# Kernel optimization log

Hardware: AMD Instinct MI355X
Metric: run time of the kernel (lower is better)

The kernel has to match this reference:

```python
"""Hybrid parallel-head-group trunk for a latent diffusion / flow-matching generator.

Inputs:
  x      (BATCH, SEQ, D_MODEL)     noisy latent tokens, raster order over a grid of width GRID_W
  c      (BATCH, D_MODEL)          per-sample conditioning (timestep + pooled condition)
  ctx    (BATCH, CTX_LEN, D_MODEL) context prefix tokens (no grid)
  c_ctx  (D_MODEL,)                learned conditioning vector used for context tokens
  per-layer weights stacked on a leading DEPTH axis
Output:
  (BATCH, SEQ, D_MODEL) latent stream after DEPTH layers.

Each layer: sandwich-RMSNorm adaLN mixer sub-layer whose mixing width is split into three
parallel head groups (bidirectional chunked GLA | 2-D DFT Fourier mixing | centred conv +
bidirectional RG-LRU) sharing one input projection and one output projection, then a
sandwich-RMSNorm adaLN SwiGLU FFN. Context tokens use the same weights and read only context;
latent tokens read the context through the final context scan states of GLA and RG-LRU.
"""
import jax
import jax.numpy as jnp
from jax import lax

D_MODEL = 1024
BATCH = 8
SEQ = 4096
DEPTH = 4

GRID_W = 64
CTX_LEN = 256
EPS = 1e-6

GLA_HEADS = 4
GLA_DK = 64
GLA_DV = 128
GLA_QK = GLA_HEADS * GLA_DK
GLA_V = GLA_HEADS * GLA_DV
GLA_RANK = 16
GLA_TAU = 16.0
GLA_CHUNK = 64

FNET_GROUPS = 4
FNET_GD = 64
FNET_W = FNET_GROUPS * FNET_GD

RG_HEADS = 4
RG_HD = 64
RG_W = RG_HEADS * RG_HD
RG_C = 8.0
CONV_W = 4
CONV_LEFT = 1

MIX_W = GLA_V + FNET_W + RG_W
D_FF = -(-8 * D_MODEL // (3 * 256)) * 256

OFF_K = GLA_QK
OFF_V = OFF_K + GLA_QK
OFF_DEC = OFF_V + GLA_V
OFF_OG = OFF_DEC + 2 * GLA_RANK
OFF_F = OFF_OG + GLA_V
OFF_RX = OFF_F + FNET_W
OFF_RG = OFF_RX + RG_W
N_IN = OFF_RG + RG_W
IN_SPLITS = (OFF_K, OFF_V, OFF_DEC, OFF_OG, OFF_F, OFF_RX, OFF_RG)


def rmsnorm(x, g):
    xf = x.astype(jnp.float32)
    y = xf * lax.rsqrt(jnp.mean(xf * xf, axis=-1, keepdims=True) + EPS)
    return (y * g.astype(jnp.float32)).astype(x.dtype)


def modulate(h, shift, scale):
    return h * (1 + scale) + shift


def rev(t):
    return jnp.flip(t, axis=1)


def swiglu(h, w_gate, w_up, w_down):
    return (jax.nn.silu(h @ w_gate) * (h @ w_up)) @ w_down


def gla_prepare(z_q, z_k, z_v, z_dec, w_dec, b_dec):
    B, T, _ = z_q.shape
    f32 = jnp.float32
    q = z_q.astype(f32).reshape(B, T, GLA_HEADS, GLA_DK) * (GLA_DK ** -0.5)
    k = z_k.astype(f32).reshape(B, T, GLA_HEADS, GLA_DK)
    v = z_v.astype(f32).reshape(B, T, GLA_HEADS, GLA_DV)
    lr = z_dec.astype(f32).reshape(B, T, 2, GLA_RANK)
    logit = jnp.einsum('btdr,drk->btdk', lr, w_dec.astype(f32)) + b_dec.astype(f32)
    log_a = (jax.nn.log_sigmoid(logit) / GLA_TAU).reshape(B, T, 2, GLA_HEADS, GLA_DK)
    return q, k, v, log_a[:, :, 0], log_a[:, :, 1]


def gla_scan(q, k, v, log_a, s0):
    B, T, H, _ = q.shape
    N = T // GLA_CHUNK

    def chunks(t):
        return t.reshape(B, N, GLA_CHUNK, H, t.shape[-1]).transpose(1, 0, 3, 2, 4)

    qc, kc, vc, gc = chunks(q), chunks(k), chunks(v), chunks(log_a)
    b = jnp.cumsum(gc, axis=3)
    b_last = b[:, :, :, -1:, :]
    q_t = qc * jnp.exp(b)
    k_t = kc * jnp.exp(-b)
    k_end = kc * jnp.exp(b_last - b)
    mask = jnp.tril(jnp.ones((GLA_CHUNK, GLA_CHUNK), dtype=bool))
    attn = jnp.where(mask, jnp.einsum('nbhik,nbhjk->nbhij', q_t, k_t), 0.0)
    o_intra = jnp.einsum('nbhij,nbhjv->nbhiv', attn, vc)

    def step(s, inp):
        q_n, k_n, v_n, d_n = inp
        o_n = jnp.einsum('bhik,bhkv->bhiv', q_n, s)
        s_new = s * d_n[:, :, 0, :, None] + jnp.einsum('bhjk,bhjv->bhkv', k_n, v_n)
        return s_new, o_n

    s_fin, o_inter = lax.scan(step, s0, (q_t, k_end, vc, jnp.exp(b_last)))
    o = (o_intra + o_inter).transpose(1, 0, 3, 2, 4).reshape(B, T, H, v.shape[-1])
    return o, s_fin


def gla_final_state(k, v, log_a):
    b = jnp.cumsum(log_a, axis=1)
    w = jnp.exp(b[:, -1:] - b)
    return jnp.einsum('bthk,bthv->bhkv', k * w, v)


def gla_norm_gate(o, z_og, g_gla):
    B, T = o.shape[:2]
    o = o * lax.rsqrt(jnp.mean(o * o, axis=-1, keepdims=True) + EPS) * g_gla.astype(jnp.float32)
    return o.reshape(B, T, GLA_V) * jax.nn.silu(z_og.astype(jnp.float32))


def fourier_mix(z_f):
    B, T, _ = z_f.shape
    fg = z_f.astype(jnp.float32).reshape(B, T, FNET_GROUPS, FNET_GD)
    y = jnp.fft.fft2(fg, axes=(1, 3), norm='ortho').real
    return y.reshape(B, T, FNET_W)


def short_conv(u, w, b):
    L = u.shape[2]
    up = jnp.pad(u, ((0, 0), (0, 0), (CONV_LEFT, CONV_W - 1 - CONV_LEFT), (0, 0)))
    w = w.astype(jnp.float32)
    out = b.astype(jnp.float32)
    for j in range(CONV_W):
        out = out + up[:, :, j:j + L] * w[j]
    return out


def rglru_coeffs(u, w_a, b_a, w_x, b_x, lam):
    B, T, _ = u.shape
    f32 = jnp.float32
    uh = u.reshape(B, T, RG_HEADS, RG_HD)
    r = jax.nn.sigmoid(jnp.einsum('bthi,hij->bthj', uh, w_a.astype(f32)).reshape(B, T, RG_W) + b_a.astype(f32))
    i = jax.nn.sigmoid(jnp.einsum('bthi,hij->bthj', uh, w_x.astype(f32)).reshape(B, T, RG_W) + b_x.astype(f32))
    log_a = -RG_C * r * jax.nn.softplus(-lam.astype(f32))
    return jnp.exp(log_a), jnp.sqrt(-jnp.expm1(2.0 * log_a)) * (i * u)


def _lin_combine(left, right):
    a_l, b_l = left
    a_r, b_r = right
    return a_l * a_r, a_r * b_l + b_r


def linear_scan(a, bx, h0):
    bx = bx.at[:, 0].add(a[:, 0] * h0)
    return lax.associative_scan(_lin_combine, (a, bx), axis=1)[1]


def rglru_bidir(u, w_rg_a, b_rg_a, w_rg_x, b_rg_x, rg_lam, h0_f, h0_b):
    a_f, bx_f = rglru_coeffs(u, w_rg_a[0], b_rg_a[0], w_rg_x[0], b_rg_x[0], rg_lam[0])
    a_b, bx_b = rglru_coeffs(u, w_rg_a[1], b_rg_a[1], w_rg_x[1], b_rg_x[1], rg_lam[1])
    h_f = linear_scan(a_f, bx_f, h0_f)
    h_b_rev = linear_scan(rev(a_b), rev(bx_b), h0_b)
    return h_f, h_b_rev


def combine_groups(o_gla, z_og, g_gla, z_f, h_rg, z_rg):
    y_gla = gla_norm_gate(o_gla, z_og, g_gla)
    y_f = fourier_mix(z_f)
    y_rg = h_rg * jax.nn.gelu(z_rg.astype(jnp.float32))
    return jnp.concatenate([y_gla, y_f, y_rg], axis=-1).astype(z_og.dtype)


def context_mixer(zc, w_dec, b_dec, g_gla, w_conv, b_conv, w_rg_a, b_rg_a, w_rg_x, b_rg_x, rg_lam, with_output):
    z_q, z_k, z_v, z_dec, z_og, z_f, z_rx, z_rg = jnp.split(zc, IN_SPLITS, axis=-1)
    B = zc.shape[0]
    q, k, v, la_f, la_b = gla_prepare(z_q, z_k, z_v, z_dec, w_dec, b_dec)
    u = short_conv(z_rx.astype(jnp.float32)[:, None], w_conv, b_conv)[:, 0]
    zeros_h = jnp.zeros((B, RG_W), jnp.float32)
    h_f, h_b_rev = rglru_bidir(u, w_rg_a, b_rg_a, w_rg_x, b_rg_x, rg_lam, zeros_h, zeros_h)
    if not with_output:
        states = (gla_final_state(k, v, la_f), gla_final_state(rev(k), rev(v), rev(la_b)),
                  h_f[:, -1], h_b_rev[:, -1])
        return states, None
    s0 = jnp.zeros((B, GLA_HEADS, GLA_DK, GLA_DV), jnp.float32)
    o_f, s_f = gla_scan(q, k, v, la_f, s0)
    o_b_rev, s_b = gla_scan(rev(q), rev(k), rev(v), rev(la_b), s0)
    y = combine_groups(o_f + rev(o_b_rev), z_og, g_gla, z_f, h_f + rev(h_b_rev), z_rg)
    return (s_f, s_b, h_f[:, -1], h_b_rev[:, -1]), y


def latent_mixer(zl, states, w_dec, b_dec, g_gla, w_conv, b_conv, w_rg_a, b_rg_a, w_rg_x, b_rg_x, rg_lam):
    z_q, z_k, z_v, z_dec, z_og, z_f, z_rx, z_rg = jnp.split(zl, IN_SPLITS, axis=-1)
    B, T, _ = zl.shape
    rows = T // GRID_W
    s_f, s_b, hf0, hb0 = states
    q, k, v, la_f, la_b = gla_prepare(z_q, z_k, z_v, z_dec, w_dec, b_dec)
    o_f, _ = gla_scan(q, k, v, la_f, s_f)
    o_b_rev, _ = gla_scan(rev(q), rev(k), rev(v), rev(la_b), s_b)
    u = short_conv(z_rx.astype(jnp.float32).reshape(B, rows, GRID_W, RG_W), w_conv, b_conv).reshape(B, T, RG_W)
    h_f, h_b_rev = rglru_bidir(u, w_rg_a, b_rg_a, w_rg_x, b_rg_x, rg_lam, hf0, hb0)
    return combine_groups(o_f + rev(o_b_rev), z_og, g_gla, z_f, h_f + rev(h_b_rev), z_rg)


def setup_inputs(seed: int = 0) -> dict:
    key = jax.random.key(seed)
    ks = jax.random.split(key, 26)
    D = D_MODEL

    def nrm(k, shape, s):
        return jax.random.normal(k, shape, jnp.float32) * s

    u = jax.random.uniform(ks[19], (DEPTH, 2, RG_W), jnp.float32, 0.9, 0.999)
    p = u ** (1.0 / RG_C)
    rg_lam = jnp.log(p) - jnp.log1p(-p)
    return {
        'x': nrm(ks[0], (BATCH, SEQ, D), 1.0),
        'c': nrm(ks[1], (BATCH, D), 1.0),
        'ctx': nrm(ks[2], (BATCH, CTX_LEN, D), 1.0),
        'c_ctx': nrm(ks[3], (D,), 1.0),
        'w_ada': nrm(ks[4], (DEPTH, D, 6 * D), D ** -0.5),
        'b_ada': nrm(ks[5], (DEPTH, 6 * D), 0.01),
        'g_pre_mix': 1.0 + nrm(ks[6], (DEPTH, D), 0.05),
        'g_post_mix': 1.0 + nrm(ks[7], (DEPTH, D), 0.05),
        'g_pre_ffn': 1.0 + nrm(ks[8], (DEPTH, D), 0.05),
        'g_post_ffn': 1.0 + nrm(ks[9], (DEPTH, D), 0.05),
        'w_in': nrm(ks[10], (DEPTH, D, N_IN), D ** -0.5),
        'w_dec': nrm(ks[11], (DEPTH, 2, GLA_RANK, GLA_QK), GLA_RANK ** -0.5),
        'b_dec': nrm(ks[12], (DEPTH, 2, GLA_QK), 0.1),
        'g_gla': 1.0 + nrm(ks[13], (DEPTH, GLA_DV), 0.05),
        'w_conv': nrm(ks[14], (DEPTH, CONV_W, RG_W), CONV_W ** -0.5),
        'b_conv': nrm(ks[15], (DEPTH, RG_W), 0.01),
        'w_rg_a': nrm(ks[16], (DEPTH, 2, RG_HEADS, RG_HD, RG_HD), RG_HD ** -0.5),
        'b_rg_a': nrm(ks[17], (DEPTH, 2, RG_W), 0.01),
        'w_rg_x': nrm(ks[18], (DEPTH, 2, RG_HEADS, RG_HD, RG_HD), RG_HD ** -0.5),
        'b_rg_x': nrm(ks[20], (DEPTH, 2, RG_W), 0.01),
        'rg_lam': rg_lam,
        'w_out': nrm(ks[21], (DEPTH, MIX_W, D), MIX_W ** -0.5),
        'w_ffn_gate': nrm(ks[22], (DEPTH, D, D_FF), D ** -0.5),
        'w_ffn_up': nrm(ks[23], (DEPTH, D, D_FF), D ** -0.5),
        'w_ffn_down': nrm(ks[24], (DEPTH, D_FF, D), D_FF ** -0.5),
    }


def reference(x, c, ctx, c_ctx, w_ada, b_ada, g_pre_mix, g_post_mix, g_pre_ffn, g_post_ffn,
              w_in, w_dec, b_dec, g_gla, w_conv, b_conv, w_rg_a, b_rg_a, w_rg_x, b_rg_x,
              rg_lam, w_out, w_ffn_gate, w_ffn_up, w_ffn_down):
    silu_c = jax.nn.silu(c)
    silu_cc = jax.nn.silu(c_ctx)
    h_ctx = ctx
    for l in range(DEPTH):
        last = l == DEPTH - 1
        mod = (silu_c @ w_ada[l] + b_ada[l])[:, None, :]
        mod_c = silu_cc @ w_ada[l] + b_ada[l]
        sh1, sc1, gt1, sh2, sc2, gt2 = jnp.split(mod, 6, axis=-1)
        csh1, csc1, cgt1, csh2, csc2, cgt2 = jnp.split(mod_c, 6, axis=-1)

        hc = modulate(rmsnorm(h_ctx, g_pre_mix[l]), csh1, csc1)
        states, yc = context_mixer(hc @ w_in[l], w_dec[l], b_dec[l], g_gla[l], w_conv[l], b_conv[l],
                                   w_rg_a[l], b_rg_a[l], w_rg_x[l], b_rg_x[l], rg_lam[l],
                                   with_output=not last)
        hl = modulate(rmsnorm(x, g_pre_mix[l]), sh1, sc1)
        yl = latent_mixer(hl @ w_in[l], states, w_dec[l], b_dec[l], g_gla[l], w_conv[l], b_conv[l],
                          w_rg_a[l], b_rg_a[l], w_rg_x[l], b_rg_x[l], rg_lam[l])
        x = x + gt1 * rmsnorm(yl @ w_out[l], g_post_mix[l])

        hf = modulate(rmsnorm(x, g_pre_ffn[l]), sh2, sc2)
        x = x + gt2 * rmsnorm(swiglu(hf, w_ffn_gate[l], w_ffn_up[l], w_ffn_down[l]), g_post_ffn[l])

        if not last:
            h_ctx = h_ctx + cgt1 * rmsnorm(yc @ w_out[l], g_post_mix[l])
            hfc = modulate(rmsnorm(h_ctx, g_pre_ffn[l]), csh2, csc2)
            h_ctx = h_ctx + cgt2 * rmsnorm(swiglu(hfc, w_ffn_gate[l], w_ffn_up[l], w_ffn_down[l]), g_post_ffn[l])
    return x
```

## Files before the change

### kernel.hip

```cpp
#include <hip/hip_runtime.h>
#include <hip/hip_cooperative_groups.h>
#include <cstdio>
#include <cstdint>
namespace cg = cooperative_groups;
namespace pg8 {
#define PG8_LAS __attribute__((address_space(3)))
typedef unsigned short bf16_t;
typedef short bf16x8 __attribute__((ext_vector_type(8)));
typedef float f32x4 __attribute__((ext_vector_type(4)));
typedef unsigned u32x4 __attribute__((ext_vector_type(4)));
constexpr int BM = 256, BK = 64, HALF = 128, HTB = HALF * BK * 2  , STAGE_BYTES = 8 * HTB, NXCD = 8, WGM = 8;

__host__ __device__ __forceinline__ int lds_byte(int r, int c) { const int st = (r >> 4) * 2 + (c >> 5), rr = r & 15, cc = c & 31, ob = rr * 64 + cc * 2; return st * 1024 + (ob ^ (((ob >> 9) & 1) << 5)); }
__host__ __device__ __forceinline__ void stage_rc(int b, int& R, int& C) { const int st = b / 1024, sb = b % 1024, swz = sb ^ (((sb >> 9) & 1) << 5); R = (st >> 1) * 16 + swz / 64; C = (st & 1) * 32 + (swz % 64) / 2; }
__host__ __device__ __forceinline__ int perm32(int rho) { const int n = rho >> 4, i = rho & 15; return 8 * (i >> 2) + 4 * n + (i & 3); }

struct Unit { int pm, pn; };
struct Gemm { const bf16_t* A; const bf16_t* Bt; int M, N, K; };

struct StaticOrder {
    int nM, nN, nwg, G, c;
    __host__ __device__ void init(int M, int N, int G_, int c_) { nM = M / BM; nN = N / BM; nwg = nM * nN; G = G_; c = c_; }
    __host__ __device__ bool next(int i, Unit& u) const {
        const long L = (long)i * G + c; if (L >= nwg) return false;
        int wgid = (int)L; { const int q = nwg / NXCD, r = nwg % NXCD, xcd = wgid % NXCD, off = wgid / NXCD; wgid = (xcd < r ? xcd * (q + 1) : r * (q + 1) + (xcd - r) * q) + off; }
        const int nig = WGM * nN, gid = wgid / nig, fm = gid * WGM, gsz = (nM - fm) < WGM ? (nM - fm) : WGM;
        u.pm = fm + ((wgid % nig) % gsz); u.pn = (wgid % nig) / gsz; return true;
    }
    __device__ __forceinline__ void a_ready(const Unit&) const {}
    __device__ __forceinline__ void done(const Unit&) const {}
};

__device__ __forceinline__ unsigned cvt_pk_bf16(float lo, float hi) { unsigned r; asm volatile("v_cvt_pk_bf16_f32 %0, %1, %2" : "=v"(r) : "v"(lo), "v"(hi)); return r; }
typedef float f32x2 __attribute__((ext_vector_type(2)));
struct EpiBf16N {
    static constexpr bool PERM = true, AFTER_DRAIN = false;
    bf16_t* O; int ldc; int nvalid;
    __device__ __forceinline__ void operator()(const f32x4 (&acc)[2][2][4][2], const Unit& u, int wr, int wc, int fr, int fq) const {
        const int row0 = u.pm * BM + wr * 64 + fr, col0 = u.pn * BM + wc * 32 + 8 * fq;
#pragma unroll
        for (int ai = 0; ai < 2; ++ai)
#pragma unroll
            for (int m = 0; m < 4; ++m) { bf16_t* rowp = O + (size_t)(row0 + ai * HALF + m * 16) * ldc;
#pragma unroll
                for (int bj = 0; bj < 2; ++bj) { const int c = col0 + bj * HALF; const f32x4 v0 = acc[ai][bj][m][0], v1 = acc[ai][bj][m][1];
                    u32x4 w; w.x = cvt_pk_bf16(v0[0], v0[1]); w.y = cvt_pk_bf16(v0[2], v0[3]); w.z = cvt_pk_bf16(v1[0], v1[1]); w.w = cvt_pk_bf16(v1[2], v1[3]);
                    if (c < nvalid) *(u32x4*)(rowp + c) = w; } }
    }
};
struct EpiF32 {
    static constexpr bool PERM = true, AFTER_DRAIN = false;
    float* O; int ldc;
    __device__ __forceinline__ void operator()(const f32x4 (&acc)[2][2][4][2], const Unit& u, int wr, int wc, int fr, int fq) const {
        const int row0 = u.pm * BM + wr * 64 + fr, col0 = u.pn * BM + wc * 32 + 8 * fq;
#pragma unroll
        for (int ai = 0; ai < 2; ++ai)
#pragma unroll
            for (int m = 0; m < 4; ++m) { float* rowp = O + (size_t)(row0 + ai * HALF + m * 16) * ldc + col0;
#pragma unroll
                for (int bj = 0; bj < 2; ++bj) { *(f32x4*)(rowp + bj * HALF) = acc[ai][bj][m][0]; *(f32x4*)(rowp + bj * HALF + 4) = acc[ai][bj][m][1]; } }
    }
};
struct EpiSwiGLU {
    static constexpr bool PERM = true, AFTER_DRAIN = false;
    bf16_t* O; int ldc;
    __device__ __forceinline__ void operator()(const f32x4 (&acc)[2][2][4][2], const Unit& u, int wr, int wc, int fr, int fq) const {
        const int row0 = u.pm * BM + wr * 64 + fr, col0 = u.pn * HALF + wc * 32 + 8 * fq;
#pragma unroll
        for (int ai = 0; ai < 2; ++ai)
#pragma unroll
            for (int m = 0; m < 4; ++m) { bf16_t* rowp = O + (size_t)(row0 + ai * HALF + m * 16) * ldc + col0;
                float h[8];
#pragma unroll
                for (int n = 0; n < 2; ++n)
#pragma unroll
                    for (int j = 0; j < 4; ++j) { const float g = acc[ai][0][m][n][j], up = acc[ai][1][m][n][j]; h[n * 4 + j] = g * __builtin_amdgcn_rcpf(1.f + __expf(-g)) * up; }
                u32x4 w; w.x = cvt_pk_bf16(h[0], h[1]); w.y = cvt_pk_bf16(h[2], h[3]); w.z = cvt_pk_bf16(h[4], h[5]); w.w = cvt_pk_bf16(h[6], h[7]);
                *(u32x4*)rowp = w; }
    }
};
template <class Epi, class Sched, bool ALIGN_EPI = false, bool SP2 = false>
__device__ __forceinline__ void gemm_phase(PG8_LAS unsigned char* lds, const Gemm g, const Sched& S, const Epi& E) {
    int tid = threadIdx.x; asm volatile("" : "+v"(tid)); const int wid = __builtin_amdgcn_readfirstlane(tid >> 6), lane = tid & 63, wr = wid >> 2, wc = wid & 3, fr = lane & 15, fq = lane >> 4;
    const int K = g.K, nt = K / BK;
    unsigned voffA[2], voffB[2];
#pragma unroll
    for (int i = 0; i < 2; ++i) { int R, C; stage_rc(tid * 16 + i * 8192, R, C); const int Rb = Epi::PERM ? ((R & ~31) + perm32(R & 31)) : R;
        voffA[i] = (unsigned)(R * K + C) * 2u; voffB[i] = (unsigned)(Rb * K + C) * 2u; }
    const size_t kstep = (size_t)(BK * 2);
    const size_t hstep = (size_t)HALF * K * 2;
    const size_t tstep = 2 * hstep;
    const unsigned ldsw = (unsigned)wid * 1024u;
    const int aoff = lds_byte(wr * 64 + fr, fq * 8), boff = lds_byte(wc * 32 + fr, fq * 8);
#define PG8_SA(b, h) (((b) * 2 + (h)) * HTB)
#define PG8_SB(b, h) ((4 + (b) * 2 + (h)) * HTB)
#define PG8_STAGE(bufoff, gbase, voff) do { _Pragma("unroll") for (int _i = 0; _i < 2; ++_i) \
        __builtin_amdgcn_global_load_lds((const unsigned*)((const char*)(gbase) + (voff)[_i]), (PG8_LAS unsigned*)(lds + (bufoff) + ldsw + _i * 8192), 16, 0, 0); } while (0)
#define PG8_LDA(dst, b, h) do { _Pragma("unroll") for (int m = 0; m < 4; ++m) _Pragma("unroll") for (int k = 0; k < 2; ++k) dst[m][k] = *(const PG8_LAS bf16x8*)(lds + PG8_SA(b, h) + aoff + m * 2048 + k * 1024); } while (0)
#define PG8_LDB(dst, b, h) do { _Pragma("unroll") for (int n = 0; n < 2; ++n) _Pragma("unroll") for (int k = 0; k < 2; ++k) dst[n][k] = *(const PG8_LAS bf16x8*)(lds + PG8_SB(b, h) + boff + n * 2048 + k * 1024); } while (0)
#define PG8_MMA(ai, bj, At, Bt) do { __builtin_amdgcn_s_setprio(1); _Pragma("unroll") for (int m = 0; m < 4; ++m) _Pragma("unroll") for (int n = 0; n < 2; ++n) _Pragma("unroll") for (int k = 0; k < 2; ++k) \
        acc[ai][bj][m][n] = __builtin_amdgcn_mfma_f32_16x16x32_bf16(Bt[n][k], At[m][k], acc[ai][bj][m][n], 0, 0, 0); __builtin_amdgcn_s_setprio(0); } while (0)
#define PG8_WAIT_V(n) asm volatile("s_waitcnt vmcnt(" #n ")" ::: "memory")
#define PG8_WAIT_L(n) asm volatile("s_waitcnt lgkmcnt(" #n ")" ::: "memory")
#define PG8_BAR __builtin_amdgcn_s_barrier()
#define PG8_SCHED __builtin_amdgcn_sched_barrier(0)
    Unit cur, nxt; int ui = 0;
    if (!S.next(0, cur)) return;
    f32x4 acc[2][2][4][2];
#pragma unroll
    for (int a = 0; a < 2; ++a)
#pragma unroll
        for (int b = 0; b < 2; ++b)
#pragma unroll
            for (int m = 0; m < 4; ++m)
#pragma unroll
                for (int n = 0; n < 2; ++n) acc[a][b][m][n] = (f32x4){0.f, 0.f, 0.f, 0.f};
    bf16x8 At[4][2], B0[2][2], B1[2][2];
    const char* cA = (const char*)g.A + (size_t)cur.pm * tstep; const char* cB = (const char*)g.Bt + (size_t)cur.pn * tstep;
    S.a_ready(cur);
    if constexpr (SP2) {
        PG8_STAGE(PG8_SB(0, 0), cB, voffB); PG8_STAGE(PG8_SB(0, 1), cB + hstep, voffB); PG8_STAGE(PG8_SA(0, 0), cA, voffA); PG8_STAGE(PG8_SA(0, 1), cA + hstep, voffA);
        if (wr == 1) PG8_BAR;
        PG8_WAIT_V(2); PG8_BAR;
        PG8_STAGE(PG8_SB(1, 0), cB + kstep, voffB); PG8_STAGE(PG8_SA(1, 0), cA + kstep, voffA); PG8_STAGE(PG8_SB(1, 1), cB + hstep + kstep, voffB);
        PG8_WAIT_V(6); PG8_BAR;
    } else {
        PG8_STAGE(PG8_SB(0, 0), cB, voffB); PG8_STAGE(PG8_SA(0, 0), cA, voffA); PG8_STAGE(PG8_SB(0, 1), cB + hstep, voffB); PG8_STAGE(PG8_SA(0, 1), cA + hstep, voffA);
        if (wr == 1) PG8_BAR;
        PG8_WAIT_V(4); PG8_BAR;
        PG8_STAGE(PG8_SB(1, 0), cB + kstep, voffB); PG8_STAGE(PG8_SA(1, 0), cA + kstep, voffA); PG8_STAGE(PG8_SB(1, 1), cB + hstep + kstep, voffB);
        PG8_WAIT_V(6); PG8_BAR;
    }
    for (;;) {
        const bool has_next = S.next(ui + 1, nxt);
        const char* nA = has_next ? (const char*)g.A + (size_t)nxt.pm * tstep : cA; const char* nB = has_next ? (const char*)g.Bt + (size_t)nxt.pn * tstep : cB;
        for (int t = 0; t < nt; t += 2) {
            const bool last = (t == nt - 2);
            const char* a1 = cA + (size_t)(t + 1) * kstep;
            const char* a2 = last ? nA : cA + (size_t)(t + 2) * kstep; const char* b2 = last ? nB : cB + (size_t)(t + 2) * kstep;
            const char* a3 = a2 + kstep; const char* b3 = b2 + kstep;
            if (last && has_next) S.a_ready(nxt);
            if constexpr (SP2) {
            PG8_LDB(B0, 0, 0); PG8_LDB(B1, 0, 1); PG8_SCHED; PG8_LDA(At, 0, 0); PG8_STAGE(PG8_SA(1, 1), a1 + hstep, voffA);
            PG8_WAIT_V(8); PG8_WAIT_L(0); PG8_BAR; PG8_MMA(0, 0, At, B0); PG8_MMA(0, 1, At, B1); PG8_BAR; PG8_SCHED;
            PG8_LDA(At, 0, 1); PG8_STAGE(PG8_SB(0, 0), b2, voffB); PG8_STAGE(PG8_SB(0, 1), b2 + hstep, voffB); PG8_STAGE(PG8_SA(0, 0), a2, voffA);
            PG8_WAIT_V(8); PG8_WAIT_L(0); PG8_BAR; PG8_MMA(1, 0, At, B0); PG8_MMA(1, 1, At, B1); PG8_BAR; PG8_SCHED;
            PG8_LDB(B0, 1, 0); PG8_LDB(B1, 1, 1); PG8_SCHED; PG8_LDA(At, 1, 0); PG8_STAGE(PG8_SA(0, 1), a2 + hstep, voffA);
            PG8_WAIT_V(8); PG8_WAIT_L(0); PG8_BAR; PG8_MMA(0, 0, At, B0); PG8_MMA(0, 1, At, B1); PG8_BAR; PG8_SCHED;
            PG8_LDA(At, 1, 1); PG8_STAGE(PG8_SB(1, 0), b3, voffB); PG8_STAGE(PG8_SB(1, 1), b3 + hstep, voffB); PG8_STAGE(PG8_SA(1, 0), a3, voffA);
            PG8_WAIT_V(8); PG8_WAIT_L(0); PG8_BAR; PG8_MMA(1, 0, At, B0); PG8_MMA(1, 1, At, B1); PG8_BAR; PG8_SCHED;
            } else {
            PG8_LDB(B0, 0, 0); PG8_SCHED; PG8_LDA(At, 0, 0); PG8_STAGE(PG8_SA(1, 1), a1 + hstep, voffA);
            PG8_WAIT_L(8); PG8_BAR; PG8_WAIT_L(0); PG8_MMA(0, 0, At, B0); PG8_BAR; PG8_SCHED;
            PG8_LDB(B1, 0, 1); PG8_STAGE(PG8_SB(0, 0), b2, voffB);
            PG8_BAR; PG8_WAIT_L(0); PG8_MMA(0, 1, At, B1); PG8_BAR;
            PG8_LDA(At, 0, 1); PG8_STAGE(PG8_SA(0, 0), a2, voffA);
            PG8_BAR; PG8_WAIT_L(0); PG8_MMA(1, 0, At, B0); PG8_BAR; PG8_SCHED;
            PG8_STAGE(PG8_SB(0, 1), b2 + hstep, voffB);
            PG8_WAIT_V(6); PG8_BAR; PG8_MMA(1, 1, At, B1); PG8_BAR;
            PG8_LDB(B0, 1, 0); PG8_SCHED; PG8_LDA(At, 1, 0); PG8_STAGE(PG8_SA(0, 1), a2 + hstep, voffA);
            PG8_WAIT_L(8); PG8_BAR; PG8_WAIT_L(0); PG8_MMA(0, 0, At, B0); PG8_BAR; PG8_SCHED;
            PG8_LDB(B1, 1, 1); PG8_STAGE(PG8_SB(1, 0), b3, voffB);
            PG8_BAR; PG8_WAIT_L(0); PG8_MMA(0, 1, At, B1); PG8_BAR;
            PG8_LDA(At, 1, 1); PG8_STAGE(PG8_SA(1, 0), a3, voffA);
            PG8_BAR; PG8_WAIT_L(0); PG8_MMA(1, 0, At, B0); PG8_BAR; PG8_SCHED;
            PG8_STAGE(PG8_SB(1, 1), b3 + hstep, voffB);
            PG8_WAIT_V(6); PG8_BAR; PG8_MMA(1, 1, At, B1); PG8_BAR;
            }
        }
        if constexpr (ALIGN_EPI) { if (wr == 0) PG8_BAR; }
        if constexpr (!Epi::AFTER_DRAIN) { E(acc, cur, wr, wc, fr, fq); S.done(cur); }
        if (!has_next) break;
#pragma unroll
        for (int a = 0; a < 2; ++a)
#pragma unroll
            for (int b = 0; b < 2; ++b)
#pragma unroll
                for (int m = 0; m < 4; ++m)
#pragma unroll
                    for (int n = 0; n < 2; ++n) acc[a][b][m][n] = (f32x4){0.f, 0.f, 0.f, 0.f};
        cur = nxt; cA = nA; cB = nB; ++ui;
        if constexpr (ALIGN_EPI) { if (wr == 1) PG8_BAR; }
    }
    PG8_WAIT_V(0);
    if constexpr (!ALIGN_EPI) { if (wr == 0) PG8_BAR; }
    PG8_BAR;
    if constexpr (Epi::AFTER_DRAIN) { E.fused(acc, cur, wr, wc, fr, fq, lds, wid, lane); S.done(cur); }
#undef PG8_SA
#undef PG8_SB
#undef PG8_STAGE
#undef PG8_LDA
#undef PG8_LDB
#undef PG8_MMA
#undef PG8_WAIT_V
#undef PG8_WAIT_L
#undef PG8_BAR
#undef PG8_SCHED
}
}
#define LAS __attribute__((address_space(3)))
typedef unsigned short bf16_t;
typedef short bf16x8 __attribute__((ext_vector_type(8)));
typedef float f32x4 __attribute__((ext_vector_type(4)));
typedef float f32x16 __attribute__((ext_vector_type(16)));
typedef unsigned u32x4 __attribute__((ext_vector_type(4)));
typedef unsigned u32x2 __attribute__((ext_vector_type(2)));

constexpr int D = 1024, NB = 8, SEQ = 4096, CTX = 256, DEPTH = 4;
constexpr int NLAT = NB * SEQ, NCTX = NB * CTX, MROWS = NLAT + NCTX;
constexpr int NIN = 2336, NINP = 2560, DFF = 2816;
constexpr int OFF_Q = 0, OFF_K = 256, OFF_V = 512, OFF_DEC = 1024, OFF_OG = 1056, OFF_F = 1568, OFF_RX = 1824, OFF_RG = 2080;
constexpr int NCHUNK = MROWS / 64;
constexpr float EPS = 1e-6f;
constexpr int NTHREADS = 512, NWAVES = 8;
constexpr int LDS_BYTES = 147456 + 256;
constexpr int MISC_OFF = 147456;
constexpr int TAB_OFF = 147456 - 34816;

constexpr size_t MiB = 1u << 20;
constexpr size_t WS_WIN = 0, WS_WOUT = 20 * MiB, WS_WGU = 28 * MiB, WS_WDN = 72 * MiB, WS_MOD = 94 * MiB, WS_WRG = 95 * MiB, WS_DEC = 96 * MiB,
                 WS_RGS = 98 * MiB, WS_HST = 101 * MiB, WS_XC = 103 * MiB, WS_HY = 111 * MiB, WS_A = 179 * MiB, WS_B = 366 * MiB, WS_FZ = 434 * MiB, WS_END = 502 * MiB, WS_CTL = 510 * MiB, CTL_BYTES = 16384;

struct Params { const float* in[25]; float* out; unsigned char* ws; int ph_lo, ph_hi; };
enum { I_X = 0, I_C, I_CTX, I_CCTX, I_WADA, I_BADA, I_GPREMIX, I_GPOSTMIX, I_GPREFFN, I_GPOSTFFN, I_WIN, I_WDEC, I_BDEC, I_GGLA, I_WCONV, I_BCONV,
       I_WRGA, I_BRGA, I_WRGX, I_BRGX, I_RGLAM, I_WOUT, I_WGATE, I_WUP, I_WDOWN };

__device__ __forceinline__ int tid_opaque() { int t = threadIdx.x; asm volatile("" : "+v"(t)); return t; }
__device__ __forceinline__ unsigned f2bf(float f) { unsigned u = __builtin_bit_cast(unsigned, f); return (u + 0x7fffu + ((u >> 16) & 1u)) >> 16; }
__device__ __forceinline__ unsigned pk2(float lo, float hi) { return f2bf(lo) | (f2bf(hi) << 16); }
__device__ __forceinline__ float bflo(unsigned w) { return __builtin_bit_cast(float, w << 16); }
__device__ __forceinline__ float bfhi(unsigned w) { return __builtin_bit_cast(float, w & 0xffff0000u); }
__device__ __forceinline__ float bf1(unsigned short h) { return __builtin_bit_cast(float, (unsigned)h << 16); }
#define BFE(v, i) (((i) & 1) ? bfhi((v)[(i) >> 1]) : bflo((v)[(i) >> 1]))
__device__ __forceinline__ float wave_sum(float v) {
#pragma unroll
    for (int o = 1; o < 64; o <<= 1) v += __shfl_xor(v, o);
    return v;
}
__device__ __forceinline__ float sigmoidf_(float x) { return __builtin_amdgcn_rcpf(1.f + __expf(-x)); }
__device__ __forceinline__ bf16x8 ldv(const LAS bf16_t* p) { return *(const LAS bf16x8*)p; }
__device__ __forceinline__ bf16x8 ldv(const bf16_t* p) { return *(const bf16x8*)p; }
template <class PA, class PB> __device__ __forceinline__ void mma64(f32x16& acc, PA a, PB b) {
#pragma unroll
    for (int k0 = 0; k0 < 64; k0 += 16) acc = __builtin_amdgcn_mfma_f32_32x32x16_bf16(ldv(a + k0), ldv(b + k0), acc, 0, 0, 0);
}
#define ACC_ROW(reg, hi) (((reg) & 3) + 8 * ((reg) >> 2) + 4 * (hi))
#define ZERO16 ((f32x16){0.f,0.f,0.f,0.f,0.f,0.f,0.f,0.f,0.f,0.f,0.f,0.f,0.f,0.f,0.f,0.f})

__device__ __forceinline__ void transpose_item(const float* W, int N, bf16_t* WT, int ldk, int k0, int n0, int drow0, LAS float* scr, int lane) {
#pragma unroll 8
    for (int i = 0; i < 32; ++i) { const int kk = 2 * i + (lane >> 5); scr[kk * 33 + (lane & 31)] = W[(size_t)(k0 + kk) * N + n0 + (lane & 31)]; }
    asm volatile("s_waitcnt lgkmcnt(0)" ::: "memory");
    const int c = lane & 7;
#pragma unroll
    for (int j = 0; j < 4; ++j) { const int n = (lane >> 3) + 8 * j; const LAS float* s = scr + (8 * c) * 33 + n;
        u32x4 o; o.x = pk2(s[0 * 33], s[1 * 33]); o.y = pk2(s[2 * 33], s[3 * 33]); o.z = pk2(s[4 * 33], s[5 * 33]); o.w = pk2(s[6 * 33], s[7 * 33]);
        *(u32x4*)(WT + (size_t)(drow0 + n) * ldk + k0 + 8 * c) = o; }
    asm volatile("s_waitcnt lgkmcnt(0)" ::: "memory");
}

__device__ __forceinline__ void phase_prologue(const Params& p, LAS unsigned char* L) {
    const int tid = tid_opaque(), lane = tid & 63, wave = tid >> 6;
    unsigned char* ws = p.ws;
    {
        LAS float* scr = (LAS float*)(L + wave * 16384);
        const int gw = blockIdx.x * NWAVES + wave, NGW = gridDim.x * NWAVES;
        constexpr int I_IN = 16 * 73, I_OUT = 16 * 32, I_G = 16 * 88, I_DN = 44 * 32, I_L = I_IN + I_OUT + 2 * I_G + I_DN;
        for (int it = gw; it < DEPTH * I_L; it += NGW) {
            const int l = it / I_L; int r = it % I_L;
            if (r < I_IN) { const int kb = r / 73, nb = r % 73; transpose_item(p.in[I_WIN] + (size_t)l * D * NIN, NIN, (bf16_t*)(ws + WS_WIN) + (size_t)l * NINP * D, D, kb * 64, nb * 32, nb * 32, scr, lane); continue; }
            r -= I_IN;
            if (r < I_OUT) { const int kb = r / 32, nb = r % 32; transpose_item(p.in[I_WOUT] + (size_t)l * D * D, D, (bf16_t*)(ws + WS_WOUT) + (size_t)l * D * D, D, kb * 64, nb * 32, nb * 32, scr, lane); continue; }
            r -= I_OUT;
            if (r < 2 * I_G) { const int up = r >= I_G; if (up) r -= I_G; const int kb = r / 88, nb = r % 88, n0 = nb * 32;
                transpose_item(p.in[up ? I_WUP : I_WGATE] + (size_t)l * D * DFF, DFF, (bf16_t*)(ws + WS_WGU) + (size_t)l * 2 * DFF * D, D, kb * 64, n0, 256 * (n0 >> 7) + (n0 & 127) + (up ? 128 : 0), scr, lane); continue; }
            r -= 2 * I_G;
            { const int kb = r / 32, nb = r % 32; transpose_item(p.in[I_WDOWN] + (size_t)l * DFF * D, D, (bf16_t*)(ws + WS_WDN) + (size_t)l * D * DFF, DFF, kb * 64, nb * 32, nb * 32, scr, lane); }
        }
        const int gt = blockIdx.x * NTHREADS + tid, NGT = gridDim.x * NTHREADS;
        constexpr int PADV = (NINP - NIN) * D / 8;
        for (int i = gt; i < DEPTH * PADV; i += NGT) { const int l = i / PADV, q = i % PADV;
            *(u32x4*)((bf16_t*)(ws + WS_WIN) + (size_t)l * NINP * D + (size_t)NIN * D + (size_t)q * 8) = (u32x4){0u, 0u, 0u, 0u}; }
        for (int i = gt; i < DEPTH * 2 * 2 * 4 * 4096; i += NGT) {
            const int in_ = i & 63, out_ = (i >> 6) & 63, head = (i >> 12) & 3, ax = (i >> 14) & 1, dir = (i >> 15) & 1, l = i >> 16;
            const float* W = p.in[ax ? I_WRGX : I_WRGA];
            ((bf16_t*)(ws + WS_WRG))[i] = (bf16_t)f2bf(W[((((size_t)l * 2 + dir) * 4 + head) * 64 + in_) * 64 + out_]);
        }
    }
    __syncthreads();
    {
        LAS float* sl = (LAS float*)L;
        LAS float* red = (LAS float*)(L + 36864);
        for (int i = tid; i < 9 * 1024; i += NTHREADS) { const int r = i >> 10, k = i & 1023; const float v = (r < 8) ? p.in[I_C][r * 1024 + k] : p.in[I_CCTX][k]; sl[i] = v / (1.f + __expf(-v)); }
        __syncthreads();
        float* MOD = (float*)(ws + WS_MOD);
        for (int item = blockIdx.x; item < DEPTH * 96; item += gridDim.x) {
            const int l = item / 96, cb = item % 96, cc = tid & 63, kg = tid >> 6;
            const float* w = p.in[I_WADA] + ((size_t)l * 1024 + kg * 128) * 6144 + cb * 64 + cc;
            float a0 = 0.f, a1 = 0.f, a2 = 0.f, a3 = 0.f, a4 = 0.f, a5 = 0.f, a6 = 0.f, a7 = 0.f, a8 = 0.f;
            const LAS float* s = sl + kg * 128;
#pragma unroll 8
            for (int k = 0; k < 128; ++k) { const float wv = w[(size_t)k * 6144];
                a0 += s[k] * wv; a1 += s[1024 + k] * wv; a2 += s[2048 + k] * wv; a3 += s[3072 + k] * wv; a4 += s[4096 + k] * wv;
                a5 += s[5120 + k] * wv; a6 += s[6144 + k] * wv; a7 += s[7168 + k] * wv; a8 += s[8192 + k] * wv; }
            LAS float* rp = red + kg * 576 + cc;
            rp[0] = a0; rp[64] = a1; rp[128] = a2; rp[192] = a3; rp[256] = a4; rp[320] = a5; rp[384] = a6; rp[448] = a7; rp[512] = a8;
            __syncthreads();
            for (int i = tid; i < 576; i += NTHREADS) { float sum = 0.f;
#pragma unroll
                for (int g = 0; g < 8; ++g) sum += red[g * 576 + i];
                const int r = i >> 6, c2 = i & 63; MOD[((size_t)l * 9 + r) * 6144 + cb * 64 + c2] = sum + p.in[I_BADA][l * 6144 + cb * 64 + c2]; }
            __syncthreads();
        }
    }
}

__device__ __forceinline__ void rows_phase(const Params& p, const bool HAS_T, int nrows, const float* xlat_src, const float* xctx_src, const float* T, const float* gpost, const float* modT, int gt_off,
                                           bool want_h, const float* gpre, const float* modH, int sh_off, int sc_off) {
    const int tid = tid_opaque(), lane = tid & 63, wave = tid >> 6;
    const int gw = blockIdx.x * NWAVES + wave, NGW = gridDim.x * NWAVES;
    float* xlat_dst = p.out; float* xctx_dst = (float*)(p.ws + WS_XC); bf16_t* H = (bf16_t*)(p.ws + WS_HY);
    for (int row = gw; row < nrows; row += NGW) {
        const bool isctx = row >= NLAT; const int mrow = isctx ? 8 : (row >> 12);
        const float* xs = isctx ? xctx_src + (size_t)(row - NLAT) * D : xlat_src + (size_t)row * D;
        f32x4 x[4];
#pragma unroll
        for (int j = 0; j < 4; ++j) x[j] = *(const f32x4*)(xs + 4 * lane + 256 * j);
        if (HAS_T) {
            f32x4 t[4]; float ss = 0.f;
#pragma unroll
            for (int j = 0; j < 4; ++j) { t[j] = *(const f32x4*)(T + (size_t)row * D + 4 * lane + 256 * j); ss += t[j].x * t[j].x + t[j].y * t[j].y + t[j].z * t[j].z + t[j].w * t[j].w; }
            const float rstd = rsqrtf(wave_sum(ss) * (1.f / D) + EPS);
            const float* mt = modT + (size_t)mrow * 6144 + gt_off;
            float* xd = isctx ? xctx_dst + (size_t)(row - NLAT) * D : xlat_dst + (size_t)row * D;
#pragma unroll
            for (int j = 0; j < 4; ++j) { const f32x4 g = *(const f32x4*)(gpost + 4 * lane + 256 * j), gt = *(const f32x4*)(mt + 4 * lane + 256 * j);
                x[j] = x[j] + gt * (t[j] * rstd * g); *(f32x4*)(xd + 4 * lane + 256 * j) = x[j]; }
        }
        if (want_h) {
            float ss = 0.f;
#pragma unroll
            for (int j = 0; j < 4; ++j) ss += x[j].x * x[j].x + x[j].y * x[j].y + x[j].z * x[j].z + x[j].w * x[j].w;
            const float rstd = rsqrtf(wave_sum(ss) * (1.f / D) + EPS);
            const float* mh = modH + (size_t)mrow * 6144;
#pragma unroll
            for (int j = 0; j < 4; ++j) { const f32x4 g = *(const f32x4*)(gpre + 4 * lane + 256 * j), sh = *(const f32x4*)(mh + sh_off + 4 * lane + 256 * j), sc = *(const f32x4*)(mh + sc_off + 4 * lane + 256 * j);
                const f32x4 h = (x[j] * rstd * g) * (sc + 1.f) + sh;
                u32x2 o; o.x = pk2(h.x, h.y); o.y = pk2(h.z, h.w); *(u32x2*)(H + (size_t)row * D + 4 * lane + 256 * j) = o; }
        }
    }
}

__device__ __forceinline__ int scan_cid(int b, int dir, int s) { return (s < 4) ? (512 + b * 4 + (dir ? 3 - s : s)) : (b * 64 + (dir ? 63 - (s - 4) : (s - 4))); }

constexpr int G_LR = 0, G_SEG = 8192, G_CUM = 10240, G_TOT = 43008, G_T0 = 43520;
__device__ __forceinline__ void gla_decays(const Params& p, LAS unsigned char* L, int l, int cid, int h) {
    const int tid = tid_opaque();
    const bf16_t* Z = (const bf16_t*)(p.ws + WS_A);
    LAS float* LR = (LAS float*)(L + G_LR); LAS float* SEG = (LAS float*)(L + G_SEG); LAS float* CUM = (LAS float*)(L + G_CUM); LAS float* TOT = (LAS float*)(L + G_TOT);
    const int r0 = cid * 64;
    if (tid < 256) { const int t = tid >> 2, q = tid & 3; const u32x4 v = *(const u32x4*)(Z + (size_t)(r0 + t) * NIN + OFF_DEC + q * 8);
#pragma unroll
        for (int i = 0; i < 8; ++i) LR[t * 32 + q * 8 + i] = BFE(v, i); }
    __syncthreads();
    const int d = tid >> 8, k = tid & 63, tq = (tid >> 6) & 3;
    float w[16];
#pragma unroll
    for (int r = 0; r < 16; ++r) w[r] = p.in[I_WDEC][(((size_t)l * 2 + d) * 16 + r) * 256 + h * 64 + k];
    const float bias = p.in[I_BDEC][((size_t)l * 2 + d) * 256 + h * 64 + k];
    float la[16];
#pragma unroll
    for (int i = 0; i < 16; ++i) { const LAS float* lr = LR + (tq * 16 + i) * 32 + d * 16; float logit = bias;
#pragma unroll
        for (int r = 0; r < 16; ++r) logit += lr[r] * w[r];
        la[i] = (fminf(logit, 0.f) - __logf(1.f + __expf(-fabsf(logit)))) * (1.f / 16.f); }
    if (d == 0) {
#pragma unroll
        for (int i = 1; i < 16; ++i) la[i] += la[i - 1];
        SEG[(0 * 4 + tq) * 64 + k] = la[15];
    } else {
#pragma unroll
        for (int i = 14; i >= 0; --i) la[i] += la[i + 1];
        SEG[(1 * 4 + tq) * 64 + k] = la[0];
    }
    __syncthreads();
    float off = 0.f, tot = 0.f;
#pragma unroll
    for (int q = 0; q < 4; ++q) { const float sv = SEG[(d * 4 + q) * 64 + k]; tot += sv; if (d == 0 ? (q < tq) : (q > tq)) off += sv; }
#pragma unroll
    for (int i = 0; i < 16; ++i) CUM[(d * 64 + tq * 16 + i) * 64 + k] = la[i] + off;
    if (tq == 0) TOT[d * 64 + k] = tot;
    __syncthreads();
}

__device__ __forceinline__ void gla_vt(const bf16_t* Z, LAS bf16_t* VT, int r0, int h) {
    const int tid = tid_opaque(), t = tid >> 3, vq = tid & 7;
#pragma unroll
    for (int half = 0; half < 2; ++half) { const u32x4 v = *(const u32x4*)(Z + (size_t)(r0 + t) * NIN + OFF_V + h * 128 + vq * 16 + half * 8);
#pragma unroll
        for (int i = 0; i < 8; ++i) VT[(vq * 16 + half * 8 + i) * 72 + t] = (bf16_t)((i & 1) ? (v[i >> 1] >> 16) : (v[i >> 1] & 0xffffu)); }
}

__device__ __forceinline__ void gla_g1(const Params& p, LAS unsigned char* L, int l, int cid, int h) {
    const int tid = tid_opaque(), lane = tid & 63, wave = tid >> 6, r = lane & 31, hi = lane >> 5;
    const bf16_t* Z = (const bf16_t*)(p.ws + WS_A);
    gla_decays(p, L, l, cid, h);
    LAS float* CUM = (LAS float*)(L + G_CUM); LAS float* TOT = (LAS float*)(L + G_TOT);
    LAS bf16_t* KEF = (LAS bf16_t*)(L + G_T0); LAS bf16_t* KEB = (LAS bf16_t*)(L + G_T0 + 9216); LAS bf16_t* VT = (LAS bf16_t*)(L + G_T0 + 18432);
    const int r0 = cid * 64;
    { const int t = tid >> 3, kq = tid & 7; const u32x4 kv = *(const u32x4*)(Z + (size_t)(r0 + t) * NIN + OFF_K + h * 64 + kq * 8);
#pragma unroll
      for (int i = 0; i < 8; ++i) { const int k = kq * 8 + i; const float kval = BFE(kv, i);
          KEF[k * 72 + t] = (bf16_t)f2bf(kval * __expf(TOT[k] - CUM[t * 64 + k]));
          KEB[k * 72 + t] = (bf16_t)f2bf(kval * __expf(TOT[64 + k] - CUM[(64 + t) * 64 + k])); } }
    gla_vt(Z, VT, r0, h);
    __syncthreads();
    const int dvb = wave & 3, dkb = wave >> 2;
    f32x16 accf = ZERO16, accb = ZERO16;
    const LAS bf16_t* aF = KEF + (dkb * 32 + r) * 72 + 8 * hi; const LAS bf16_t* aB = KEB + (dkb * 32 + r) * 72 + 8 * hi; const LAS bf16_t* bV = VT + (dvb * 32 + r) * 72 + 8 * hi;
    mma64(accf, aF, bV); mma64(accb, aB, bV);
    bf16_t* US = (bf16_t*)(p.ws + WS_B);
    bf16_t* uf = US + ((size_t)((cid * 4 + h) * 2 + 0) * 128 + dvb * 32 + r) * 64 + dkb * 32 + 4 * hi;
    bf16_t* ub = US + ((size_t)((cid * 4 + h) * 2 + 1) * 128 + dvb * 32 + r) * 64 + dkb * 32 + 4 * hi;
#pragma unroll
    for (int g = 0; g < 4; ++g) { u32x2 o; o.x = pk2(accf[4 * g], accf[4 * g + 1]); o.y = pk2(accf[4 * g + 2], accf[4 * g + 3]); *(u32x2*)(uf + 8 * g) = o;
        o.x = pk2(accb[4 * g], accb[4 * g + 1]); o.y = pk2(accb[4 * g + 2], accb[4 * g + 3]); *(u32x2*)(ub + 8 * g) = o; }
    if (tid < 128) ((float*)(p.ws + WS_DEC))[(size_t)((cid * 4 + h) * 2 + (tid >> 6)) * 64 + (tid & 63)] = __expf(TOT[tid]);
    __syncthreads();
}

__device__ __forceinline__ void gla_g2(const Params& p, int item) {
    const int gid = item * NTHREADS + tid_opaque(), dk4 = gid & 15, dv = (gid >> 4) & 127, seq = gid >> 11, dir = seq & 1, h = (seq >> 1) & 3, b = seq >> 3;
    bf16_t* US = (bf16_t*)(p.ws + WS_B); const float* DEC = (const float*)(p.ws + WS_DEC);
    float s0 = 0.f, s1 = 0.f, s2 = 0.f, s3 = 0.f;
#pragma unroll 4
    for (int s = 0; s < 68; ++s) {
        const int cid = scan_cid(b, dir, s); const size_t tile = (size_t)((cid * 4 + h) * 2 + dir);
        u32x2* up = (u32x2*)(US + (tile * 128 + dv) * 64 + dk4 * 4);
        const u32x2 u = *up; const f32x4 d = *(const f32x4*)(DEC + tile * 64 + dk4 * 4);
        u32x2 o; o.x = pk2(s0, s1); o.y = pk2(s2, s3); *up = o;
        s0 = s0 * d.x + bflo(u.x); s1 = s1 * d.y + bfhi(u.x); s2 = s2 * d.z + bflo(u.y); s3 = s3 * d.w + bfhi(u.y);
    }
}

__device__ __forceinline__ void gla_g3(const Params& p, LAS unsigned char* L, int l, int cid, int h) {
    const int tid = tid_opaque(), lane = tid & 63, wave = tid >> 6, r = lane & 31, hi = lane >> 5;
    const bf16_t* Z = (const bf16_t*)(p.ws + WS_A);
    gla_decays(p, L, l, cid, h);
    LAS float* CUM = (LAS float*)(L + G_CUM);
    LAS bf16_t* QF = (LAS bf16_t*)(L + G_T0); LAS bf16_t* KF = (LAS bf16_t*)(L + G_T0 + 9216); LAS bf16_t* QB = (LAS bf16_t*)(L + G_T0 + 18432); LAS bf16_t* KB = (LAS bf16_t*)(L + G_T0 + 27648);
    LAS bf16_t* VT = (LAS bf16_t*)(L + G_T0 + 36864); LAS bf16_t* AF = (LAS bf16_t*)(L + G_T0 + 55296); LAS bf16_t* AB = (LAS bf16_t*)(L + G_T0 + 64512);
    LAS float* OST = (LAS float*)L;
    const int r0 = cid * 64;
    { const int t = tid >> 3, kq = tid & 7;
      const u32x4 qv = *(const u32x4*)(Z + (size_t)(r0 + t) * NIN + OFF_Q + h * 64 + kq * 8), kv = *(const u32x4*)(Z + (size_t)(r0 + t) * NIN + OFF_K + h * 64 + kq * 8);
      float qf[8], kf[8], qb[8], kb[8];
#pragma unroll
      for (int i = 0; i < 8; ++i) { const int k = kq * 8 + i; const float q = BFE(qv, i) * 0.125f, kk = BFE(kv, i), bw = CUM[t * 64 + k], cw = CUM[(64 + t) * 64 + k];
          qf[i] = q * __expf(bw); kf[i] = kk * __expf(-bw); qb[i] = q * __expf(cw); kb[i] = kk * __expf(-cw); }
      u32x4 o;
      o.x = pk2(qf[0], qf[1]); o.y = pk2(qf[2], qf[3]); o.z = pk2(qf[4], qf[5]); o.w = pk2(qf[6], qf[7]); *(LAS u32x4*)(QF + t * 72 + kq * 8) = o;
      o.x = pk2(kf[0], kf[1]); o.y = pk2(kf[2], kf[3]); o.z = pk2(kf[4], kf[5]); o.w = pk2(kf[6], kf[7]); *(LAS u32x4*)(KF + t * 72 + kq * 8) = o;
      o.x = pk2(qb[0], qb[1]); o.y = pk2(qb[2], qb[3]); o.z = pk2(qb[4], qb[5]); o.w = pk2(qb[6], qb[7]); *(LAS u32x4*)(QB + t * 72 + kq * 8) = o;
      o.x = pk2(kb[0], kb[1]); o.y = pk2(kb[2], kb[3]); o.z = pk2(kb[4], kb[5]); o.w = pk2(kb[6], kb[7]); *(LAS u32x4*)(KB + t * 72 + kq * 8) = o; }
    gla_vt(Z, VT, r0, h);
    __syncthreads();
    {
      const int bw = wave >> 2, ib = wave & 1, jb = (wave >> 1) & 1;
      f32x16 acc = ZERO16;
      const bool live = bw ? (jb >= ib) : (jb <= ib);
      if (live) { if (bw) mma64(acc, QB + (ib * 32 + r) * 72 + 8 * hi, KB + (jb * 32 + r) * 72 + 8 * hi); else mma64(acc, QF + (ib * 32 + r) * 72 + 8 * hi, KF + (jb * 32 + r) * 72 + 8 * hi); }
      LAS bf16_t* AT = bw ? AB : AF; const int j = jb * 32 + r;
#pragma unroll
      for (int reg = 0; reg < 16; ++reg) { const int i = ib * 32 + ACC_ROW(reg, hi); const bool keep = bw ? (j >= i) : (j <= i); AT[i * 72 + j] = (bf16_t)f2bf(keep ? acc[reg] : 0.f); } }
    __syncthreads();
    const int tb = wave & 1, dvb = wave >> 1;
    f32x16 acc = ZERO16;
    { const LAS bf16_t* bV = VT + (dvb * 32 + r) * 72 + 8 * hi;
      mma64(acc, AF + (tb * 32 + r) * 72 + 8 * hi, bV); mma64(acc, AB + (tb * 32 + r) * 72 + 8 * hi, bV);
      const bf16_t* US = (const bf16_t*)(p.ws + WS_B);
      const bf16_t* sF = US + ((size_t)((cid * 4 + h) * 2 + 0) * 128 + dvb * 32 + r) * 64 + 8 * hi; const bf16_t* sB = US + ((size_t)((cid * 4 + h) * 2 + 1) * 128 + dvb * 32 + r) * 64 + 8 * hi;
      mma64(acc, QF + (tb * 32 + r) * 72 + 8 * hi, sF); mma64(acc, QB + (tb * 32 + r) * 72 + 8 * hi, sB); }
#pragma unroll
    for (int reg = 0; reg < 16; ++reg) OST[(tb * 32 + ACC_ROW(reg, hi)) * 132 + dvb * 32 + r] = acc[reg];
    __syncthreads();
    { const int t = tid >> 3, part = tid & 7; float o[16]; float ss = 0.f;
#pragma unroll
      for (int i = 0; i < 16; ++i) { o[i] = OST[t * 132 + part * 16 + i]; ss += o[i] * o[i]; }
      ss += __shfl_xor(ss, 1); ss += __shfl_xor(ss, 2); ss += __shfl_xor(ss, 4);
      const float rstd = rsqrtf(ss * (1.f / 128.f) + EPS);
      const float* gg = p.in[I_GGLA] + l * 128 + part * 16;
      bf16_t* Y = (bf16_t*)(p.ws + WS_HY) + (size_t)(r0 + t) * D + h * 128 + part * 16;
#pragma unroll
      for (int half = 0; half < 2; ++half) { const u32x4 og = *(const u32x4*)(Z + (size_t)(r0 + t) * NIN + OFF_OG + h * 128 + part * 16 + half * 8); float y[8];
#pragma unroll
          for (int i = 0; i < 8; ++i) { const float z = BFE(og, i); y[i] = o[half * 8 + i] * rstd * gg[half * 8 + i] * (z * __builtin_amdgcn_rcpf(1.f + __expf(-z))); }
          u32x4 w; w.x = pk2(y[0], y[1]); w.y = pk2(y[2], y[3]); w.z = pk2(y[4], y[5]); w.w = pk2(y[6], y[7]); *(u32x4*)(Y + half * 8) = w; } }
    __syncthreads();
}

constexpr int R_UB = 0, R_UF = 9216, R_AA = 25600, R_BX = 58368;
template <bool FINAL>
__device__ __forceinline__ void rg_item(const Params& p, LAS unsigned char* L, int l, int cid, int head) {
    const int tid = tid_opaque(), lane = tid & 63, wave = tid >> 6, r = lane & 31, hi = lane >> 5;
    const bf16_t* Z = (const bf16_t*)(p.ws + WS_A);
    LAS bf16_t* UB = (LAS bf16_t*)(L + R_UB); LAS float* UF = (LAS float*)(L + R_UF); LAS float* AA = (LAS float*)(L + R_AA); LAS float* BX = (LAS float*)(L + R_BX);
    const int r0 = cid * 64;
    { const int t = tid >> 3, cq = tid & 7, ch0 = head * 64 + cq * 8;
      int pos, len, lbase;
      if (cid < 512) { pos = t; len = 64; lbase = r0; } else { const int n = (cid - 512) & 3; pos = n * 64 + t; len = 256; lbase = r0 - n * 64; }
      float u[8];
#pragma unroll
      for (int i = 0; i < 8; ++i) u[i] = p.in[I_BCONV][l * 256 + ch0 + i];
#pragma unroll
      for (int j = 0; j < 4; ++j) { const int pp = pos + j - 1;
          if (pp >= 0 && pp < len) { const u32x4 zv = *(const u32x4*)(Z + (size_t)(lbase + pp) * NIN + OFF_RX + ch0); const float* wc = p.in[I_WCONV] + ((size_t)l * 4 + j) * 256 + ch0;
#pragma unroll
              for (int i = 0; i < 8; ++i) u[i] += wc[i] * BFE(zv, i); } }
      u32x4 o; o.x = pk2(u[0], u[1]); o.y = pk2(u[2], u[3]); o.z = pk2(u[4], u[5]); o.w = pk2(u[6], u[7]); *(LAS u32x4*)(UB + t * 72 + cq * 8) = o;
      *(LAS f32x4*)(UF + t * 64 + cq * 8) = (f32x4){u[0], u[1], u[2], u[3]}; *(LAS f32x4*)(UF + t * 64 + cq * 8 + 4) = (f32x4){u[4], u[5], u[6], u[7]}; }
    __syncthreads();
    { const int tb = wave & 1, ob = (wave >> 1) & 1, dir = wave >> 2;
      const bf16_t* WRG = (const bf16_t*)(p.ws + WS_WRG);
      const bf16_t* bA = WRG + ((((size_t)(l * 2 + dir) * 2 + 0) * 4 + head) * 64 + ob * 32 + r) * 64 + 8 * hi;
      const bf16_t* bXw = WRG + ((((size_t)(l * 2 + dir) * 2 + 1) * 4 + head) * 64 + ob * 32 + r) * 64 + 8 * hi;
      const LAS bf16_t* aU = UB + (tb * 32 + r) * 72 + 8 * hi;
      f32x16 accA = ZERO16, accX = ZERO16; mma64(accA, aU, bA); mma64(accX, aU, bXw);
      const int ch = ob * 32 + r, gch = head * 64 + ch;
      const float ba = p.in[I_BRGA][(l * 2 + dir) * 256 + gch], bx_ = p.in[I_BRGX][(l * 2 + dir) * 256 + gch], lam = p.in[I_RGLAM][(l * 2 + dir) * 256 + gch];
      const float sp = fmaxf(-lam, 0.f) + log1pf(__expf(-fabsf(lam)));
#pragma unroll
      for (int reg = 0; reg < 16; ++reg) { const int tt = tb * 32 + ACC_ROW(reg, hi);
          const float rr = sigmoidf_(accA[reg] + ba), ii = sigmoidf_(accX[reg] + bx_), loga = -8.f * rr * sp, a = __expf(loga), x2 = 2.f * loga;
          const float om = (x2 > -0.25f) ? -x2 * (1.f + 0.5f * x2 * (1.f + (1.f / 3.f) * x2 * (1.f + 0.25f * x2 * (1.f + 0.2f * x2)))) : 1.f - __expf(x2), mult = __builtin_amdgcn_sqrtf(om);
          AA[(dir * 64 + tt) * 64 + ch] = a; BX[(dir * 64 + tt) * 64 + ch] = mult * ii * UF[tt * 64 + ch]; } }
    __syncthreads();
    if (tid < 128) { const int dir = tid >> 6, ch = tid & 63;
        if (!FINAL) { float hh = 0.f, P = 1.f;
#pragma unroll 4
            for (int s = 0; s < 64; ++s) { const int t = dir ? 63 - s : s; const float a = AA[(dir * 64 + t) * 64 + ch]; hh = a * hh + BX[(dir * 64 + t) * 64 + ch]; P *= a; }
            float* RGS = (float*)(p.ws + WS_RGS) + (size_t)(((cid * 4 + head) * 2 + dir) * 2) * 64 + ch; RGS[0] = P; RGS[64] = hh;
        } else { float hh = ((const float*)(p.ws + WS_HST))[(size_t)(cid * 2 + dir) * 256 + head * 64 + ch];
#pragma unroll 4
            for (int s = 0; s < 64; ++s) { const int t = dir ? 63 - s : s; hh = AA[(dir * 64 + t) * 64 + ch] * hh + BX[(dir * 64 + t) * 64 + ch]; BX[(dir * 64 + t) * 64 + ch] = hh; } } }
    __syncthreads();
    if (FINAL) { const int t = tid >> 3, cq = tid & 7;
        const u32x4 zg = *(const u32x4*)(Z + (size_t)(r0 + t) * NIN + OFF_RG + head * 64 + cq * 8); float y[8];
#pragma unroll
        for (int i = 0; i < 8; ++i) { const float hs = BX[t * 64 + cq * 8 + i] + BX[(64 + t) * 64 + cq * 8 + i], z = BFE(zg, i);
            const float yy = 0.7978845608028654f * (z + 0.044715f * z * z * z), ge = z * (1.f - __builtin_amdgcn_rcpf(1.f + __expf(2.f * yy))); y[i] = hs * ge; }
        u32x4 w; w.x = pk2(y[0], y[1]); w.y = pk2(y[2], y[3]); w.z = pk2(y[4], y[5]); w.w = pk2(y[6], y[7]);
        *(u32x4*)((bf16_t*)(p.ws + WS_HY) + (size_t)(r0 + t) * D + 768 + head * 64 + cq * 8) = w;
        __syncthreads(); }
}
__device__ __forceinline__ void rg_r2(const Params& p, int item) {
    const int gid = item * NTHREADS + tid_opaque(), ch = gid & 255, dir = (gid >> 8) & 1, b = gid >> 9, head = ch >> 6, c = ch & 63;
    const float* RGS = (const float*)(p.ws + WS_RGS); float* HST = (float*)(p.ws + WS_HST);
    float hh = 0.f;
#pragma unroll 4
    for (int s = 0; s < 68; ++s) { const int cid = scan_cid(b, dir, s); const float* q = RGS + (size_t)(((cid * 4 + head) * 2 + dir) * 2) * 64 + c;
        HST[(size_t)(cid * 2 + dir) * 256 + ch] = hh; hh = q[0] * hh + q[64]; }
}

__device__ __forceinline__ void fourier_tables(LAS unsigned char* L) {
    LAS bf16_t* CM = (LAS bf16_t*)(L + TAB_OFF); LAS bf16_t* SM = (LAS bf16_t*)(L + TAB_OFF + 9216); LAS float* COST = (LAS float*)(L + TAB_OFF + 18432);
    for (int i = tid_opaque(); i < 4096; i += NTHREADS) { COST[i] = cospif((float)i * (1.f / 2048.f)); const int rr = i >> 6, c = i & 63; const float a = (float)((rr * c) & 63) * (1.f / 32.f);
        CM[rr * 72 + c] = (bf16_t)f2bf(cospif(a)); SM[rr * 72 + c] = (bf16_t)f2bf(sinpif(a)); }
    __syncthreads();
}
__device__ __forceinline__ void fourier_f1(const Params& p, LAS unsigned char* L, int b, int g, int tab) {
    const int tid = tid_opaque(), lane = tid & 63, wave = tid >> 6, r = lane & 31, hi = lane >> 5;
    const bf16_t* Z = (const bf16_t*)(p.ws + WS_A); bf16_t* FZ = (bf16_t*)(p.ws + WS_FZ);
    const LAS bf16_t* CM = (const LAS bf16_t*)(L + TAB_OFF); const LAS bf16_t* SM = (const LAS bf16_t*)(L + TAB_OFF + 9216); const LAS float* COST = (const LAS float*)(L + TAB_OFF + 18432);
    const int set = wave >> 2, wl = wave & 3;
    LAS bf16_t* X = (LAS bf16_t*)(L + set * 27648); LAS bf16_t* AT = X + 4608; LAS bf16_t* BT = X + 9216;
    for (int it = 0; it < 4; ++it) {
#pragma unroll
        for (int s = 0; s < 2; ++s) { const int ta = tab * 8 + it * 2 + s, tb = tid >> 3, cq = tid & 7;
            *(LAS u32x4*)((LAS bf16_t*)(L + s * 27648) + tb * 72 + cq * 8) = *(const u32x4*)(Z + (size_t)(b * 4096 + 64 * tb + ta) * NIN + OFF_F + g * 64 + cq * 8); }
        __syncthreads();
        { const int tbb = wl & 1, mb = wl >> 1; f32x16 aC = ZERO16, aS = ZERO16;
          const LAS bf16_t* aX = X + (tbb * 32 + r) * 72 + 8 * hi;
          mma64(aC, aX, CM + (mb * 32 + r) * 72 + 8 * hi); mma64(aS, aX, SM + (mb * 32 + r) * 72 + 8 * hi);
          const int m = mb * 32 + r;
#pragma unroll
          for (int q = 0; q < 4; ++q) { u32x2 o; o.x = pk2(aC[4 * q], aC[4 * q + 1]); o.y = pk2(aC[4 * q + 2], aC[4 * q + 3]); *(LAS u32x2*)(AT + m * 72 + tbb * 32 + 8 * q + 4 * hi) = o;
              o.x = pk2(-aS[4 * q], -aS[4 * q + 1]); o.y = pk2(-aS[4 * q + 2], -aS[4 * q + 3]); *(LAS u32x2*)(BT + m * 72 + tbb * 32 + 8 * q + 4 * hi) = o; } }
        __syncthreads();
        { const int kab = wl & 1, mb = wl >> 1; f32x16 zr = ZERO16, z1 = ZERO16, z2 = ZERO16;
          const LAS bf16_t* aC = CM + (kab * 32 + r) * 72 + 8 * hi; const LAS bf16_t* aS = SM + (kab * 32 + r) * 72 + 8 * hi;
          const LAS bf16_t* bA = AT + (mb * 32 + r) * 72 + 8 * hi; const LAS bf16_t* bB = BT + (mb * 32 + r) * 72 + 8 * hi;
          mma64(zr, aC, bA); mma64(zr, aS, bB); mma64(z1, aC, bB); mma64(z2, aS, bA);
          const int ta = tab * 8 + it * 2 + set, m = mb * 32 + r;
#pragma unroll
          for (int reg = 0; reg < 16; ++reg) { const int ka = kab * 32 + ACC_ROW(reg, hi), idx = (ta * ka) & 4095; const float cs = COST[idx], sn = COST[(idx + 3072) & 4095];
              const float re = zr[reg], im = z1[reg] - z2[reg];
              bf16_t* o = FZ + ((((size_t)(b * 4 + g) * 64 + ta) * 64 + ka) * 2) * 64 + m;
              o[0] = (bf16_t)f2bf(re * cs + im * sn); o[64] = (bf16_t)f2bf(im * cs - re * sn); } }
    }
    __syncthreads();
}
__device__ __forceinline__ void fourier_f2(const Params& p, LAS unsigned char* L, int b, int g, int kap) {
    const int tid = tid_opaque(), lane = tid & 63, wave = tid >> 6, r = lane & 31, hi = lane >> 5;
    const bf16_t* FZ = (const bf16_t*)(p.ws + WS_FZ);
    const LAS bf16_t* CM = (const LAS bf16_t*)(L + TAB_OFF); const LAS bf16_t* SM = (const LAS bf16_t*)(L + TAB_OFF + 9216);
#pragma unroll
    for (int j = 0; j < 4; ++j) { const int piece = tid + NTHREADS * j, set = piece >> 10, pp = piece & 1023, ta = pp >> 4, ri = (pp >> 3) & 1, mq = pp & 7, ka = kap * 2 + set;
        const u32x4 v = *(const u32x4*)(FZ + ((((size_t)(b * 4 + g) * 64 + ta) * 64 + ka) * 2 + ri) * 64 + mq * 8);
        LAS bf16_t* ZT = (LAS bf16_t*)(L + set * 18432 + ri * 9216);
#pragma unroll
        for (int i = 0; i < 8; ++i) ZT[(mq * 8 + i) * 72 + ta] = (bf16_t)((i & 1) ? (v[i >> 1] >> 16) : (v[i >> 1] & 0xffffu)); }
    __syncthreads();
    { const int set = wave >> 2, wl = wave & 3, kbb = wl & 1, mb = wl >> 1, ka = kap * 2 + set;
      const LAS bf16_t* ZR = (const LAS bf16_t*)(L + set * 18432); const LAS bf16_t* ZI = ZR + 4608;
      f32x16 acc = ZERO16;
      mma64(acc, CM + (kbb * 32 + r) * 72 + 8 * hi, ZR + (mb * 32 + r) * 72 + 8 * hi); mma64(acc, SM + (kbb * 32 + r) * 72 + 8 * hi, ZI + (mb * 32 + r) * 72 + 8 * hi);
      bf16_t* Y = (bf16_t*)(p.ws + WS_HY);
#pragma unroll
      for (int reg = 0; reg < 16; ++reg) { const int kb = kbb * 32 + ACC_ROW(reg, hi); Y[(size_t)(b * 4096 + ka + 64 * kb) * D + 512 + g * 64 + mb * 32 + r] = (bf16_t)f2bf(acc[reg] * (1.f / 512.f)); } }
    __syncthreads();
}
__device__ __forceinline__ void fourier_ctx(const Params& p, LAS unsigned char* L, int b, int g, int mq) {
    const int tid = tid_opaque();
    const bf16_t* Z = (const bf16_t*)(p.ws + WS_A);
    LAS bf16_t* XC = (LAS bf16_t*)L; LAS float* AC = (LAS float*)(L + 32768); LAS float* BC = (LAS float*)(L + 49152); const LAS float* COST = (const LAS float*)(L + TAB_OFF + 18432);
#pragma unroll
    for (int j = 0; j < 4; ++j) { const int piece = tid + NTHREADS * j, t = piece >> 3, cq = piece & 7;
        *(LAS u32x4*)(XC + t * 64 + cq * 8) = *(const u32x4*)(Z + (size_t)(NLAT + b * 256 + t) * NIN + OFF_F + g * 64 + cq * 8); }
    __syncthreads();
    const int mi = tid & 15, m = mq * 16 + mi, t0 = tid >> 4;
    for (int j = 0; j < 8; ++j) { const int t = t0 + 32 * j; float a = 0.f, bi = 0.f;
        for (int c = 0; c < 64; ++c) { const float x = bf1(XC[t * 64 + c]); const int idx = ((m * c) & 63) * 64; a += x * COST[idx]; bi -= x * COST[(idx + 3072) & 4095]; }
        AC[t * 16 + mi] = a; BC[t * 16 + mi] = bi; }
    __syncthreads();
    float acc[8];
#pragma unroll
    for (int j = 0; j < 8; ++j) acc[j] = 0.f;
    for (int t = 0; t < 256; ++t) { const float a = AC[t * 16 + mi], bi = BC[t * 16 + mi];
#pragma unroll
        for (int j = 0; j < 8; ++j) { const int k = t0 + 32 * j, idx = ((k * t) & 255) * 16; acc[j] += COST[idx] * a + COST[(idx + 3072) & 4095] * bi; } }
    bf16_t* Y = (bf16_t*)(p.ws + WS_HY);
#pragma unroll
    for (int j = 0; j < 8; ++j) { const int k = t0 + 32 * j; Y[(size_t)(NLAT + b * 256 + k) * D + 512 + g * 64 + m] = (bf16_t)f2bf(acc[j] * (1.f / 128.f)); }
    __syncthreads();
}

#define RLX_AGENT __ATOMIC_RELAXED, __HIP_MEMORY_SCOPE_AGENT
#define XB_TMO      128
#define XB_XCNT(j)  (256  + 64 * (j))
#define XB_XSUB(j)  (1280 + 64 * (j))
#define XB_XGEN(j)  (2304 + 64 * (j))
#define XB_TOP      3328
#define XB_TOPGEN   3392
#define XCD_BAR_WORDS 3456
#define XB_SPIN_CAP (1u << 18)

__device__ __forceinline__ unsigned xb_ld(unsigned* p)              { return __hip_atomic_load(p, __ATOMIC_RELAXED, __HIP_MEMORY_SCOPE_AGENT); }
__device__ __forceinline__ unsigned xb_add(unsigned* p, unsigned v) { return __hip_atomic_fetch_add(p, v, __ATOMIC_RELAXED, __HIP_MEMORY_SCOPE_AGENT); }
__device__ __forceinline__ unsigned xb_xcc_id() { return (unsigned)__builtin_amdgcn_s_getreg((3 << 11) | 20) & 0xFu; }
#define XB_SPIN(cond, bar) do { unsigned _sp = 0; while (cond) { __builtin_amdgcn_s_sleep(1); \
    if ((++_sp & 255u) == 0u) { if (xb_ld(&(bar)[XB_TMO])) break; if (_sp > XB_SPIN_CAP) { atomicAdd(&(bar)[XB_TMO], 1u); break; } } } } while (0)

struct XcdBarrier {
    unsigned* bar; unsigned x;
    volatile LAS unsigned* st;
};

__device__ __forceinline__ XcdBarrier xcd_barrier_post(unsigned* bar, volatile LAS unsigned* st) {
    XcdBarrier b; b.bar = bar; b.x = xb_xcc_id(); b.st = st;
    if (threadIdx.x == 0) (void)xb_add(&bar[XB_XCNT(b.x)], 1u);
    return b;
}
__device__ __forceinline__ void xcd_barrier_complete(unsigned* bar, unsigned x, unsigned& nloc, unsigned& nx) {
    const unsigned G = gridDim.x * gridDim.y * gridDim.z;
    unsigned sum, cnt, mine, sp = 0u;
    for (;;) {
        sum = 0u; cnt = 0u; mine = 0u;
#pragma unroll
        for (unsigned j = 0; j < 16; ++j) { const unsigned c = xb_ld(&bar[XB_XCNT(j)]); sum += c; cnt += (c > 0u) ? 1u : 0u; mine = (j == x) ? c : mine; }
        if (sum == G) break;
        __builtin_amdgcn_s_sleep(1);
        if ((++sp & 255u) == 0u) { if (xb_ld(&bar[XB_TMO])) break; if (sp > XB_SPIN_CAP) { atomicAdd(&bar[XB_TMO], 1u); break; } }
    }
    nloc = mine > 0u ? mine : 1u; nx = cnt > 0u ? cnt : 1u;
}

__device__ __forceinline__ void xcd_barrier(const XcdBarrier& b) {
    asm volatile("s_waitcnt vmcnt(0)" ::: "memory");
    __syncthreads();
    if (threadIdx.x == 0) {
        unsigned* bar = b.bar;
        __builtin_amdgcn_s_waitcnt(0);
        unsigned nloc = b.st[0], nx = b.st[1];
        if (nloc == 0u) { xcd_barrier_complete(bar, b.x, nloc, nx); b.st[0] = nloc; b.st[1] = nx; }
        const unsigned old = xb_add(&bar[XB_XSUB(b.x)], 1u);
        const unsigned gen = old / nloc;
        if (old + 1u == (gen + 1u) * nloc) {
            __builtin_amdgcn_fence(__ATOMIC_RELEASE, "agent");
            asm volatile("s_waitcnt vmcnt(0)" ::: "memory");
            const unsigned og = xb_add(&bar[XB_TOP], 1u);
            const unsigned tg = og / nx;
            if (og + 1u == (tg + 1u) * nx) xb_add(&bar[XB_TOPGEN], 1u);
            else XB_SPIN(xb_ld(&bar[XB_TOPGEN]) == tg, bar);
            __builtin_amdgcn_fence(__ATOMIC_ACQUIRE, "agent");
            xb_add(&bar[XB_XGEN(b.x)], 1u);
            asm volatile("s_waitcnt vmcnt(0)" ::: "memory");
        } else {
            XB_SPIN(xb_ld(&bar[XB_XGEN(b.x)]) == gen, bar);
            __builtin_amdgcn_fence(__ATOMIC_ACQUIRE, "agent");
            asm volatile("s_waitcnt vmcnt(0)" ::: "memory");
        }
    }
    __syncthreads();
}
constexpr int NPHASES = 2 + 9 * DEPTH;
#ifndef PROBE_DUP
#define PROBE_DUP 0
#endif
__global__ void __launch_bounds__(NTHREADS, 2) mega_fwd(Params p) {
    extern __shared__ __attribute__((aligned(16))) unsigned char lds_raw[];
    LAS unsigned char* L = (LAS unsigned char*)lds_raw;
    cg::grid_group grid = cg::this_grid();
    if (threadIdx.x < 64) ((volatile LAS unsigned*)(L + MISC_OFF))[threadIdx.x] = 0u;
    __syncthreads();
    XcdBarrier xbar = xcd_barrier_post((unsigned*)(p.ws + WS_CTL), (volatile LAS unsigned*)(L + MISC_OFF));
    unsigned char* ws = p.ws;
    const float* MOD = (const float*)(ws + WS_MOD);
    const int G = gridDim.x, bx = blockIdx.x;
    for (int ph = p.ph_lo; ph < p.ph_hi; ++ph) {
        if (ph == 0) { phase_prologue(p, L); if (PROBE_DUP & 64) { __syncthreads(); phase_prologue(p, L); } }
        else if (ph != 1) {
            const int l = (ph - 2) / 9, sub = (ph - 2) % 9; const bool last = (l == DEPTH - 1);
            const int mrows = last ? NLAT : MROWS, nchunk = last ? 512 : NCHUNK;
            const float* modl = MOD + (size_t)l * 9 * 6144;
            const float* xlat = (l == 0) ? p.in[I_X] : p.out; const float* xctx = (l == 0) ? p.in[I_CTX] : (const float*)(ws + WS_XC);
            const int dupbit = (sub == 0) ? 1 : (sub == 4) ? 2 : (sub == 6) ? 4 : (sub == 7) ? 8 : (sub == 1) ? 16 : (sub == 3) ? 32 : 0;
            for (int rep = 0; rep < ((PROBE_DUP & dupbit) ? 2 : 1); ++rep)
            switch (sub) {
            case 0: { pg8::Gemm g{(const bf16_t*)(ws + WS_HY), (const bf16_t*)(ws + WS_WIN) + (size_t)l * NINP * D, MROWS, NINP, D}; pg8::StaticOrder S; S.init(MROWS, NINP, G, bx);
                      pg8::EpiBf16N E{(bf16_t*)(ws + WS_A), NIN, NIN}; pg8::gemm_phase<pg8::EpiBf16N, pg8::StaticOrder, true, true>(L, g, S, E); } break;
            case 1: { fourier_tables(L);
                      for (int j = bx; j < 256; j += G) fourier_f1(p, L, j >> 5, (j >> 3) & 3, j & 7);
                      if (!last) for (int j = (bx + 128) % G; j < 128; j += G) fourier_ctx(p, L, j >> 4, (j >> 2) & 3, j & 3);
                      for (int j = bx; j < NCHUNK * 4; j += G) gla_g1(p, L, l, j >> 2, j & 3);
                      for (int j = (bx + 128) % G; j < NCHUNK * 4; j += G) rg_item<false>(p, L, l, j >> 2, j & 3); } break;
            case 2: { fourier_tables(L);
                      for (int j = bx; j < 256; j += G) gla_g2(p, j);
                      for (int j = bx; j < 8; j += G) rg_r2(p, j);
                      for (int j = bx; j < 1024; j += G) fourier_f2(p, L, j >> 7, (j >> 5) & 3, j & 31); } break;
            case 3: { const int nG = nchunk * 4;
                      for (int j = bx; j < nG; j += G) gla_g3(p, L, l, j >> 2, j & 3);
                      for (int j = (bx + 128) % G; j < nG; j += G) rg_item<true>(p, L, l, j >> 2, j & 3); } break;
            case 4: { pg8::Gemm g{(const bf16_t*)(ws + WS_HY), (const bf16_t*)(ws + WS_WOUT) + (size_t)l * D * D, mrows, D, D}; pg8::StaticOrder S; S.init(mrows, D, G, bx);
                      pg8::EpiF32 E{(float*)(ws + WS_B), D}; pg8::gemm_phase<pg8::EpiF32, pg8::StaticOrder, true, true>(L, g, S, E); } break;
            case 5: break;
            case 6: { pg8::Gemm g{(const bf16_t*)(ws + WS_HY), (const bf16_t*)(ws + WS_WGU) + (size_t)l * 2 * DFF * D, mrows, 2 * DFF, D}; pg8::StaticOrder S; S.init(mrows, 2 * DFF, G, bx);
                      pg8::EpiSwiGLU E{(bf16_t*)(ws + WS_A), DFF}; pg8::gemm_phase<pg8::EpiSwiGLU, pg8::StaticOrder, true, true>(L, g, S, E); } break;
            case 7: { pg8::Gemm g{(const bf16_t*)(ws + WS_A), (const bf16_t*)(ws + WS_WDN) + (size_t)l * D * DFF, mrows, D, DFF}; pg8::StaticOrder S; S.init(mrows, D, G, bx);
                      pg8::EpiF32 E{(float*)(ws + WS_B), D}; pg8::gemm_phase<pg8::EpiF32, pg8::StaticOrder, true, true>(L, g, S, E); } break;
            default: break;
            }
        }
        {
            const int l = (ph < 2) ? 0 : (ph - 2) / 9, sub = (ph < 2) ? -1 : (ph - 2) % 9; const bool last = (l == DEPTH - 1);
            if (ph == 1 || sub == 5 || sub == 8) {
                const bool has_t = (ph != 1), r2 = (sub == 8);
                const float* modl = MOD + (size_t)l * 9 * 6144;
                const float* xlat = (l == 0 && !r2) ? p.in[I_X] : p.out; const float* xctx = (l == 0 && !r2) ? p.in[I_CTX] : (const float*)(ws + WS_XC);
                const int lh = r2 ? (last ? l : l + 1) : l;
                rows_phase(p, has_t, (last && has_t) ? NLAT : MROWS, xlat, xctx, (const float*)(ws + WS_B), p.in[r2 ? I_GPOSTFFN : I_GPOSTMIX] + l * D, modl, r2 ? 5120 : 2048,
                           !(r2 && last), p.in[(sub == 5) ? I_GPREFFN : I_GPREMIX] + lh * D, MOD + (size_t)lh * 9 * 6144, (sub == 5) ? 3072 : 0, (sub == 5) ? 4096 : 1024);
            }
        }
        if (ph + 1 < p.ph_hi) { if (ph == 0) grid.sync(); else xcd_barrier(xbar); }
    }
}

#ifndef MK_SPLIT
#define MK_SPLIT 0
#endif
extern "C" void kernel_launch(void* const* d_in, const int* in_sizes, int n_in, void* d_out, int out_size, void* d_ws, size_t ws_size, hipStream_t stream) {
    static int grid = 0;
    if (grid == 0) {
        int dev = 0, cus = 0, per_cu = 0;
        if (n_in != 25 || ws_size < WS_CTL + CTL_BYTES) { fprintf(stderr, "kernel_launch: unexpected inputs (n_in %d, ws %zu)\n", n_in, ws_size); grid = -1; return; }
        hipGetDevice(&dev); hipDeviceGetAttribute(&cus, hipDeviceAttributeMultiprocessorCount, dev);
        if (hipFuncSetAttribute((const void*)mega_fwd, hipFuncAttributeMaxDynamicSharedMemorySize, LDS_BYTES) != hipSuccess) fprintf(stderr, "kernel_launch: hipFuncSetAttribute failed\n");
        if (hipOccupancyMaxActiveBlocksPerMultiprocessor(&per_cu, (const void*)mega_fwd, NTHREADS, LDS_BYTES) != hipSuccess || per_cu < 1) { fprintf(stderr, "kernel_launch: occupancy query gave %d\n", per_cu); per_cu = 1; }
        (void)hipGetLastError();
        grid = cus * 1;
    }
    if (grid < 0) return;
    if (hipMemsetAsync((char*)d_ws + WS_CTL, 0, CTL_BYTES, stream) != hipSuccess) fprintf(stderr, "kernel_launch: memset failed\n");
    Params p{};
    for (int i = 0; i < 25; ++i) p.in[i] = (const float*)d_in[i];
    p.out = (float*)d_out; p.ws = (unsigned char*)d_ws;
#if MK_SPLIT
    for (int ph = 0; ph < NPHASES; ++ph) { p.ph_lo = ph; p.ph_hi = ph + 1; hipLaunchKernelGGL(mega_fwd, dim3(grid), dim3(NTHREADS), LDS_BYTES, stream, p); }
#else
    p.ph_lo = 0; p.ph_hi = NPHASES;
    void* args[] = {&p};
    hipError_t e = hipLaunchCooperativeKernel((const void*)mega_fwd, dim3(grid), dim3(NTHREADS), args, LDS_BYTES, stream);
    if (e != hipSuccess) fprintf(stderr, "kernel_launch: cooperative launch failed: %s (grid %d)\n", hipGetErrorString(e), grid);
#endif
}
```

Measured before the change: 6.811 ms.

## Software-pipeline GLA and RG-LRU chunk loops with register prefetch and hoisted weights

Converts the per-item GLA (g1, g3) and RG-LRU chunk processing into persistent per-block loops. Each iteration prefetches the next chunk's Z inputs into registers while the current chunk computes. Per-head constants (decay projection weights, bias, norm gains, conv weights, RG weights) are loaded once per loop instead of once per item, since the head index stays fixed when the stride is a multiple of 4. Scan unroll factors are also raised. The changes trade extra register pressure, and possibly lower occupancy, for less global latency and fewer redundant weight loads.

New measurement: 6.550 ms. 1.04x faster.

```diff
diff --git a/kernel.hip b/kernel.hip
--- a/kernel.hip
+++ b/kernel.hip
@@ -354,20 +354,23 @@
 __device__ __forceinline__ int scan_cid(int b, int dir, int s) { return (s < 4) ? (512 + b * 4 + (dir ? 3 - s : s)) : (b * 64 + (dir ? 63 - (s - 4) : (s - 4))); }
 
 constexpr int G_LR = 0, G_SEG = 8192, G_CUM = 10240, G_TOT = 43008, G_T0 = 43520;
-__device__ __forceinline__ void gla_decays(const Params& p, LAS unsigned char* L, int l, int cid, int h) {
-    const int tid = tid_opaque();
-    const bf16_t* Z = (const bf16_t*)(p.ws + WS_A);
+struct GlaIn { u32x4 zdec, qv, kv, vv0, vv1, og0, og1; };
+template <bool G3> __device__ __forceinline__ GlaIn gla_load(const bf16_t* Z, int cid, int h, int tid) {
+    GlaIn r; const int r0 = cid * 64, t = tid >> 3, q8 = tid & 7; const bf16_t* zr = Z + (size_t)(r0 + t) * NIN;
+    r.zdec = *(const u32x4*)(Z + (size_t)(r0 + ((tid >> 2) & 63)) * NIN + OFF_DEC + (tid & 3) * 8);
+    r.kv = *(const u32x4*)(zr + OFF_K + h * 64 + q8 * 8);
+    r.vv0 = *(const u32x4*)(zr + OFF_V + h * 128 + q8 * 16); r.vv1 = *(const u32x4*)(zr + OFF_V + h * 128 + q8 * 16 + 8);
+    if (G3) { r.qv = *(const u32x4*)(zr + OFF_Q + h * 64 + q8 * 8); r.og0 = *(const u32x4*)(zr + OFF_OG + h * 128 + q8 * 16); r.og1 = *(const u32x4*)(zr + OFF_OG + h * 128 + q8 * 16 + 8); }
+    else { r.qv = r.kv; r.og0 = r.kv; r.og1 = r.kv; }
+    return r;
+}
+__device__ __forceinline__ void gla_decays(LAS unsigned char* L, const u32x4& zdec, const float (&w)[16], float bias, int tid) {
     LAS float* LR = (LAS float*)(L + G_LR); LAS float* SEG = (LAS float*)(L + G_SEG); LAS float* CUM = (LAS float*)(L + G_CUM); LAS float* TOT = (LAS float*)(L + G_TOT);
-    const int r0 = cid * 64;
-    if (tid < 256) { const int t = tid >> 2, q = tid & 3; const u32x4 v = *(const u32x4*)(Z + (size_t)(r0 + t) * NIN + OFF_DEC + q * 8);
-#pragma unroll
-        for (int i = 0; i < 8; ++i) LR[t * 32 + q * 8 + i] = BFE(v, i); }
+    if (tid < 256) { const int t = tid >> 2, q = tid & 3;
+#pragma unroll
+        for (int i = 0; i < 8; ++i) LR[t * 32 + q * 8 + i] = BFE(zdec, i); }
     __syncthreads();
     const int d = tid >> 8, k = tid & 63, tq = (tid >> 6) & 3;
-    float w[16];
-#pragma unroll
-    for (int r = 0; r < 16; ++r) w[r] = p.in[I_WDEC][(((size_t)l * 2 + d) * 16 + r) * 256 + h * 64 + k];
-    const float bias = p.in[I_BDEC][((size_t)l * 2 + d) * 256 + h * 64 + k];
     float la[16];
 #pragma unroll
     for (int i = 0; i < 16; ++i) { const LAS float* lr = LR + (tq * 16 + i) * 32 + d * 16; float logit = bias;
@@ -392,48 +395,59 @@
     if (tq == 0) TOT[d * 64 + k] = tot;
     __syncthreads();
 }
-
-__device__ __forceinline__ void gla_vt(const bf16_t* Z, LAS bf16_t* VT, int r0, int h) {
-    const int tid = tid_opaque(), t = tid >> 3, vq = tid & 7;
-#pragma unroll
-    for (int half = 0; half < 2; ++half) { const u32x4 v = *(const u32x4*)(Z + (size_t)(r0 + t) * NIN + OFF_V + h * 128 + vq * 16 + half * 8);
-#pragma unroll
-        for (int i = 0; i < 8; ++i) VT[(vq * 16 + half * 8 + i) * 72 + t] = (bf16_t)((i & 1) ? (v[i >> 1] >> 16) : (v[i >> 1] & 0xffffu)); }
-}
-
-__device__ __forceinline__ void gla_g1(const Params& p, LAS unsigned char* L, int l, int cid, int h) {
-    const int tid = tid_opaque(), lane = tid & 63, wave = tid >> 6, r = lane & 31, hi = lane >> 5;
-    const bf16_t* Z = (const bf16_t*)(p.ws + WS_A);
-    gla_decays(p, L, l, cid, h);
+__device__ __forceinline__ void gla_vt(LAS bf16_t* VT, const u32x4& v0, const u32x4& v1, int tid) {
+    const int t = tid >> 3, vq = tid & 7;
+#pragma unroll
+    for (int i = 0; i < 8; ++i) { VT[(vq * 16 + i) * 72 + t] = (bf16_t)((i & 1) ? (v0[i >> 1] >> 16) : (v0[i >> 1] & 0xffffu));
+        VT[(vq * 16 + 8 + i) * 72 + t] = (bf16_t)((i & 1) ? (v1[i >> 1] >> 16) : (v1[i >> 1] & 0xffffu)); }
+}
+#define GLA_PHASE_CONSTS() \
+    const int tid = tid_opaque(), lane = tid & 63, wave = tid >> 6, r = lane & 31, hi = lane >> 5; \
+    const bf16_t* Z = (const bf16_t*)(p.ws + WS_A); \
+    float w[16]; float bias; \
+    { const int d = tid >> 8, k = tid & 63; \
+      _Pragma("unroll") for (int rr = 0; rr < 16; ++rr) w[rr] = p.in[I_WDEC][(((size_t)l * 2 + d) * 16 + rr) * 256 + h * 64 + k]; \
+      bias = p.in[I_BDEC][((size_t)l * 2 + d) * 256 + h * 64 + k]; }
+
+__device__ __forceinline__ void gla_g1_loop(const Params& p, LAS unsigned char* L, int l, int j0, int G, int nitems) {
+    if (j0 >= nitems) return;
+    const int h = j0 & 3;
+    GLA_PHASE_CONSTS();
     LAS float* CUM = (LAS float*)(L + G_CUM); LAS float* TOT = (LAS float*)(L + G_TOT);
     LAS bf16_t* KEF = (LAS bf16_t*)(L + G_T0); LAS bf16_t* KEB = (LAS bf16_t*)(L + G_T0 + 9216); LAS bf16_t* VT = (LAS bf16_t*)(L + G_T0 + 18432);
-    const int r0 = cid * 64;
-    { const int t = tid >> 3, kq = tid & 7; const u32x4 kv = *(const u32x4*)(Z + (size_t)(r0 + t) * NIN + OFF_K + h * 64 + kq * 8);
-#pragma unroll
-      for (int i = 0; i < 8; ++i) { const int k = kq * 8 + i; const float kval = BFE(kv, i);
-          KEF[k * 72 + t] = (bf16_t)f2bf(kval * __expf(TOT[k] - CUM[t * 64 + k]));
-          KEB[k * 72 + t] = (bf16_t)f2bf(kval * __expf(TOT[64 + k] - CUM[(64 + t) * 64 + k])); } }
-    gla_vt(Z, VT, r0, h);
-    __syncthreads();
-    const int dvb = wave & 3, dkb = wave >> 2;
-    f32x16 accf = ZERO16, accb = ZERO16;
-    const LAS bf16_t* aF = KEF + (dkb * 32 + r) * 72 + 8 * hi; const LAS bf16_t* aB = KEB + (dkb * 32 + r) * 72 + 8 * hi; const LAS bf16_t* bV = VT + (dvb * 32 + r) * 72 + 8 * hi;
-    mma64(accf, aF, bV); mma64(accb, aB, bV);
-    bf16_t* US = (bf16_t*)(p.ws + WS_B);
-    bf16_t* uf = US + ((size_t)((cid * 4 + h) * 2 + 0) * 128 + dvb * 32 + r) * 64 + dkb * 32 + 4 * hi;
-    bf16_t* ub = US + ((size_t)((cid * 4 + h) * 2 + 1) * 128 + dvb * 32 + r) * 64 + dkb * 32 + 4 * hi;
-#pragma unroll
-    for (int g = 0; g < 4; ++g) { u32x2 o; o.x = pk2(accf[4 * g], accf[4 * g + 1]); o.y = pk2(accf[4 * g + 2], accf[4 * g + 3]); *(u32x2*)(uf + 8 * g) = o;
-        o.x = pk2(accb[4 * g], accb[4 * g + 1]); o.y = pk2(accb[4 * g + 2], accb[4 * g + 3]); *(u32x2*)(ub + 8 * g) = o; }
-    if (tid < 128) ((float*)(p.ws + WS_DEC))[(size_t)((cid * 4 + h) * 2 + (tid >> 6)) * 64 + (tid & 63)] = __expf(TOT[tid]);
-    __syncthreads();
+    GlaIn cur = gla_load<false>(Z, j0 >> 2, h, tid);
+    for (int j = j0; j < nitems; j += G) {
+        const int cid = j >> 2;
+        GlaIn nxt = cur; if (j + G < nitems) nxt = gla_load<false>(Z, (j + G) >> 2, h, tid);
+        gla_decays(L, cur.zdec, w, bias, tid);
+        { const int t = tid >> 3, kq = tid & 7;
+#pragma unroll
+          for (int i = 0; i < 8; ++i) { const int k = kq * 8 + i; const float kval = BFE(cur.kv, i);
+              KEF[k * 72 + t] = (bf16_t)f2bf(kval * __expf(TOT[k] - CUM[t * 64 + k]));
+              KEB[k * 72 + t] = (bf16_t)f2bf(kval * __expf(TOT[64 + k] - CUM[(64 + t) * 64 + k])); } }
+        gla_vt(VT, cur.vv0, cur.vv1, tid);
+        __syncthreads();
+        const int dvb = wave & 3, dkb = wave >> 2;
+        f32x16 accf = ZERO16, accb = ZERO16;
+        const LAS bf16_t* aF = KEF + (dkb * 32 + r) * 72 + 8 * hi; const LAS bf16_t* aB = KEB + (dkb * 32 + r) * 72 + 8 * hi; const LAS bf16_t* bV = VT + (dvb * 32 + r) * 72 + 8 * hi;
+        mma64(accf, aF, bV); mma64(accb, aB, bV);
+        bf16_t* US = (bf16_t*)(p.ws + WS_B);
+        bf16_t* uf = US + ((size_t)((cid * 4 + h) * 2 + 0) * 128 + dvb * 32 + r) * 64 + dkb * 32 + 4 * hi;
+        bf16_t* ub = US + ((size_t)((cid * 4 + h) * 2 + 1) * 128 + dvb * 32 + r) * 64 + dkb * 32 + 4 * hi;
+#pragma unroll
+        for (int g = 0; g < 4; ++g) { u32x2 o; o.x = pk2(accf[4 * g], accf[4 * g + 1]); o.y = pk2(accf[4 * g + 2], accf[4 * g + 3]); *(u32x2*)(uf + 8 * g) = o;
+            o.x = pk2(accb[4 * g], accb[4 * g + 1]); o.y = pk2(accb[4 * g + 2], accb[4 * g + 3]); *(u32x2*)(ub + 8 * g) = o; }
+        if (tid < 128) ((float*)(p.ws + WS_DEC))[(size_t)((cid * 4 + h) * 2 + (tid >> 6)) * 64 + (tid & 63)] = __expf(TOT[tid]);
+        __syncthreads();
+        cur = nxt;
+    }
 }
 
 __device__ __forceinline__ void gla_g2(const Params& p, int item) {
     const int gid = item * NTHREADS + tid_opaque(), dk4 = gid & 15, dv = (gid >> 4) & 127, seq = gid >> 11, dir = seq & 1, h = (seq >> 1) & 3, b = seq >> 3;
     bf16_t* US = (bf16_t*)(p.ws + WS_B); const float* DEC = (const float*)(p.ws + WS_DEC);
     float s0 = 0.f, s1 = 0.f, s2 = 0.f, s3 = 0.f;
-#pragma unroll 4
+#pragma unroll 17
     for (int s = 0; s < 68; ++s) {
         const int cid = scan_cid(b, dir, s); const size_t tile = (size_t)((cid * 4 + h) * 2 + dir);
         u32x2* up = (u32x2*)(US + (tile * 128 + dv) * 64 + dk4 * 4);
@@ -443,115 +457,147 @@
     }
 }
 
-__device__ __forceinline__ void gla_g3(const Params& p, LAS unsigned char* L, int l, int cid, int h) {
-    const int tid = tid_opaque(), lane = tid & 63, wave = tid >> 6, r = lane & 31, hi = lane >> 5;
-    const bf16_t* Z = (const bf16_t*)(p.ws + WS_A);
-    gla_decays(p, L, l, cid, h);
+__device__ __forceinline__ void gla_g3_loop(const Params& p, LAS unsigned char* L, int l, int j0, int G, int nitems) {
+    if (j0 >= nitems) return;
+    const int h = j0 & 3;
+    GLA_PHASE_CONSTS();
     LAS float* CUM = (LAS float*)(L + G_CUM);
     LAS bf16_t* QF = (LAS bf16_t*)(L + G_T0); LAS bf16_t* KF = (LAS bf16_t*)(L + G_T0 + 9216); LAS bf16_t* QB = (LAS bf16_t*)(L + G_T0 + 18432); LAS bf16_t* KB = (LAS bf16_t*)(L + G_T0 + 27648);
     LAS bf16_t* VT = (LAS bf16_t*)(L + G_T0 + 36864); LAS bf16_t* AF = (LAS bf16_t*)(L + G_T0 + 55296); LAS bf16_t* AB = (LAS bf16_t*)(L + G_T0 + 64512);
     LAS float* OST = (LAS float*)L;
-    const int r0 = cid * 64;
-    { const int t = tid >> 3, kq = tid & 7;
-      const u32x4 qv = *(const u32x4*)(Z + (size_t)(r0 + t) * NIN + OFF_Q + h * 64 + kq * 8), kv = *(const u32x4*)(Z + (size_t)(r0 + t) * NIN + OFF_K + h * 64 + kq * 8);
-      float qf[8], kf[8], qb[8], kb[8];
-#pragma unroll
-      for (int i = 0; i < 8; ++i) { const int k = kq * 8 + i; const float q = BFE(qv, i) * 0.125f, kk = BFE(kv, i), bw = CUM[t * 64 + k], cw = CUM[(64 + t) * 64 + k];
-          qf[i] = q * __expf(bw); kf[i] = kk * __expf(-bw); qb[i] = q * __expf(cw); kb[i] = kk * __expf(-cw); }
-      u32x4 o;
-      o.x = pk2(qf[0], qf[1]); o.y = pk2(qf[2], qf[3]); o.z = pk2(qf[4], qf[5]); o.w = pk2(qf[6], qf[7]); *(LAS u32x4*)(QF + t * 72 + kq * 8) = o;
-      o.x = pk2(kf[0], kf[1]); o.y = pk2(kf[2], kf[3]); o.z = pk2(kf[4], kf[5]); o.w = pk2(kf[6], kf[7]); *(LAS u32x4*)(KF + t * 72 + kq * 8) = o;
-      o.x = pk2(qb[0], qb[1]); o.y = pk2(qb[2], qb[3]); o.z = pk2(qb[4], qb[5]); o.w = pk2(qb[6], qb[7]); *(LAS u32x4*)(QB + t * 72 + kq * 8) = o;
-      o.x = pk2(kb[0], kb[1]); o.y = pk2(kb[2], kb[3]); o.z = pk2(kb[4], kb[5]); o.w = pk2(kb[6], kb[7]); *(LAS u32x4*)(KB + t * 72 + kq * 8) = o; }
-    gla_vt(Z, VT, r0, h);
-    __syncthreads();
-    {
-      const int bw = wave >> 2, ib = wave & 1, jb = (wave >> 1) & 1;
-      f32x16 acc = ZERO16;
-      const bool live = bw ? (jb >= ib) : (jb <= ib);
-      if (live) { if (bw) mma64(acc, QB + (ib * 32 + r) * 72 + 8 * hi, KB + (jb * 32 + r) * 72 + 8 * hi); else mma64(acc, QF + (ib * 32 + r) * 72 + 8 * hi, KF + (jb * 32 + r) * 72 + 8 * hi); }
-      LAS bf16_t* AT = bw ? AB : AF; const int j = jb * 32 + r;
-#pragma unroll
-      for (int reg = 0; reg < 16; ++reg) { const int i = ib * 32 + ACC_ROW(reg, hi); const bool keep = bw ? (j >= i) : (j <= i); AT[i * 72 + j] = (bf16_t)f2bf(keep ? acc[reg] : 0.f); } }
-    __syncthreads();
-    const int tb = wave & 1, dvb = wave >> 1;
-    f32x16 acc = ZERO16;
-    { const LAS bf16_t* bV = VT + (dvb * 32 + r) * 72 + 8 * hi;
-      mma64(acc, AF + (tb * 32 + r) * 72 + 8 * hi, bV); mma64(acc, AB + (tb * 32 + r) * 72 + 8 * hi, bV);
-      const bf16_t* US = (const bf16_t*)(p.ws + WS_B);
-      const bf16_t* sF = US + ((size_t)((cid * 4 + h) * 2 + 0) * 128 + dvb * 32 + r) * 64 + 8 * hi; const bf16_t* sB = US + ((size_t)((cid * 4 + h) * 2 + 1) * 128 + dvb * 32 + r) * 64 + 8 * hi;
-      mma64(acc, QF + (tb * 32 + r) * 72 + 8 * hi, sF); mma64(acc, QB + (tb * 32 + r) * 72 + 8 * hi, sB); }
-#pragma unroll
-    for (int reg = 0; reg < 16; ++reg) OST[(tb * 32 + ACC_ROW(reg, hi)) * 132 + dvb * 32 + r] = acc[reg];
-    __syncthreads();
-    { const int t = tid >> 3, part = tid & 7; float o[16]; float ss = 0.f;
-#pragma unroll
-      for (int i = 0; i < 16; ++i) { o[i] = OST[t * 132 + part * 16 + i]; ss += o[i] * o[i]; }
-      ss += __shfl_xor(ss, 1); ss += __shfl_xor(ss, 2); ss += __shfl_xor(ss, 4);
-      const float rstd = rsqrtf(ss * (1.f / 128.f) + EPS);
-      const float* gg = p.in[I_GGLA] + l * 128 + part * 16;
-      bf16_t* Y = (bf16_t*)(p.ws + WS_HY) + (size_t)(r0 + t) * D + h * 128 + part * 16;
-#pragma unroll
-      for (int half = 0; half < 2; ++half) { const u32x4 og = *(const u32x4*)(Z + (size_t)(r0 + t) * NIN + OFF_OG + h * 128 + part * 16 + half * 8); float y[8];
-#pragma unroll
-          for (int i = 0; i < 8; ++i) { const float z = BFE(og, i); y[i] = o[half * 8 + i] * rstd * gg[half * 8 + i] * (z * __builtin_amdgcn_rcpf(1.f + __expf(-z))); }
-          u32x4 w; w.x = pk2(y[0], y[1]); w.y = pk2(y[2], y[3]); w.z = pk2(y[4], y[5]); w.w = pk2(y[6], y[7]); *(u32x4*)(Y + half * 8) = w; } }
-    __syncthreads();
+    float gg[16];
+#pragma unroll
+    for (int i = 0; i < 16; ++i) gg[i] = p.in[I_GGLA][l * 128 + (tid & 7) * 16 + i];
+    GlaIn cur = gla_load<true>(Z, j0 >> 2, h, tid);
+    for (int j = j0; j < nitems; j += G) {
+        const int cid = j >> 2, r0 = cid * 64;
+        GlaIn nxt = cur; if (j + G < nitems) nxt = gla_load<true>(Z, (j + G) >> 2, h, tid);
+        gla_decays(L, cur.zdec, w, bias, tid);
+        { const int t = tid >> 3, kq = tid & 7;
+          float qf[8], kf[8], qb[8], kb[8];
+#pragma unroll
+          for (int i = 0; i < 8; ++i) { const int k = kq * 8 + i; const float q = BFE(cur.qv, i) * 0.125f, kk = BFE(cur.kv, i), bw = CUM[t * 64 + k], cw = CUM[(64 + t) * 64 + k];
+              qf[i] = q * __expf(bw); kf[i] = kk * __expf(-bw); qb[i] = q * __expf(cw); kb[i] = kk * __expf(-cw); }
+          u32x4 o;
+          o.x = pk2(qf[0], qf[1]); o.y = pk2(qf[2], qf[3]); o.z = pk2(qf[4], qf[5]); o.w = pk2(qf[6], qf[7]); *(LAS u32x4*)(QF + t * 72 + kq * 8) = o;
+          o.x = pk2(kf[0], kf[1]); o.y = pk2(kf[2], kf[3]); o.z = pk2(kf[4], kf[5]); o.w = pk2(kf[6], kf[7]); *(LAS u32x4*)(KF + t * 72 + kq * 8) = o;
+          o.x = pk2(qb[0], qb[1]); o.y = pk2(qb[2], qb[3]); o.z = pk2(qb[4], qb[5]); o.w = pk2(qb[6], qb[7]); *(LAS u32x4*)(QB + t * 72 + kq * 8) = o;
+          o.x = pk2(kb[0], kb[1]); o.y = pk2(kb[2], kb[3]); o.z = pk2(kb[4], kb[5]); o.w = pk2(kb[6], kb[7]); *(LAS u32x4*)(KB + t * 72 + kq * 8) = o; }
+        gla_vt(VT, cur.vv0, cur.vv1, tid);
+        __syncthreads();
+        {
+          const int bw = wave >> 2, ib = wave & 1, jb = (wave >> 1) & 1;
+          f32x16 acc = ZERO16;
+          const bool live = bw ? (jb >= ib) : (jb <= ib);
+          if (live) { if (bw) mma64(acc, QB + (ib * 32 + r) * 72 + 8 * hi, KB + (jb * 32 + r) * 72 + 8 * hi); else mma64(acc, QF + (ib * 32 + r) * 72 + 8 * hi, KF + (jb * 32 + r) * 72 + 8 * hi); }
+          LAS bf16_t* AT = bw ? AB : AF; const int jj = jb * 32 + r;
+#pragma unroll
+          for (int reg = 0; reg < 16; ++reg) { const int i = ib * 32 + ACC_ROW(reg, hi); const bool keep = bw ? (jj >= i) : (jj <= i); AT[i * 72 + jj] = (bf16_t)f2bf(keep ? acc[reg] : 0.f); } }
+        __syncthreads();
+        const int tb = wave & 1, dvb = wave >> 1;
+        f32x16 acc = ZERO16;
+        { const bf16_t* US = (const bf16_t*)(p.ws + WS_B);
+          const bf16_t* sF = US + ((size_t)((cid * 4 + h) * 2 + 0) * 128 + dvb * 32 + r) * 64 + 8 * hi; const bf16_t* sB = US + ((size_t)((cid * 4 + h) * 2 + 1) * 128 + dvb * 32 + r) * 64 + 8 * hi;
+          mma64(acc, QF + (tb * 32 + r) * 72 + 8 * hi, sF); mma64(acc, QB + (tb * 32 + r) * 72 + 8 * hi, sB);
+          const LAS bf16_t* bV = VT + (dvb * 32 + r) * 72 + 8 * hi;
+          mma64(acc, AF + (tb * 32 + r) * 72 + 8 * hi, bV); mma64(acc, AB + (tb * 32 + r) * 72 + 8 * hi, bV); }
+#pragma unroll
+        for (int reg = 0; reg < 16; ++reg) OST[(tb * 32 + ACC_ROW(reg, hi)) * 132 + dvb * 32 + r] = acc[reg];
+        __syncthreads();
+        { const int t = tid >> 3, part = tid & 7; float o[16]; float ss = 0.f;
+#pragma unroll
+          for (int i = 0; i < 16; ++i) { o[i] = OST[t * 132 + part * 16 + i]; ss += o[i] * o[i]; }
+          ss += __shfl_xor(ss, 1); ss += __shfl_xor(ss, 2); ss += __shfl_xor(ss, 4);
+          const float rstd = rsqrtf(ss * (1.f / 128.f) + EPS);
+          bf16_t* Y = (bf16_t*)(p.ws + WS_HY) + (size_t)(r0 + t) * D + h * 128 + part * 16;
+          float y[16];
+#pragma unroll
+          for (int i = 0; i < 8; ++i) { const float z0 = BFE(cur.og0, i), z1 = BFE(cur.og1, i);
+              y[i] = o[i] * rstd * gg[i] * (z0 * __builtin_amdgcn_rcpf(1.f + __expf(-z0))); y[8 + i] = o[8 + i] * rstd * gg[8 + i] * (z1 * __builtin_amdgcn_rcpf(1.f + __expf(-z1))); }
+          u32x4 wv; wv.x = pk2(y[0], y[1]); wv.y = pk2(y[2], y[3]); wv.z = pk2(y[4], y[5]); wv.w = pk2(y[6], y[7]); *(u32x4*)Y = wv;
+          wv.x = pk2(y[8], y[9]); wv.y = pk2(y[10], y[11]); wv.z = pk2(y[12], y[13]); wv.w = pk2(y[14], y[15]); *(u32x4*)(Y + 8) = wv; }
+        __syncthreads();
+        cur = nxt;
+    }
 }
 
 constexpr int R_UB = 0, R_UF = 9216, R_AA = 25600, R_BX = 58368;
+struct RgIn { u32x4 z0, z1, z2, z3, zg; };
+template <bool FINAL> __device__ __forceinline__ RgIn rg_load(const bf16_t* Z, int cid, int head, int tid) {
+    RgIn r; const int t = tid >> 3, cq = tid & 7, ch0 = head * 64 + cq * 8, r0 = cid * 64;
+    int pos, len, lbase;
+    if (cid < 512) { pos = t; len = 64; lbase = r0; } else { const int n = (cid - 512) & 3; pos = n * 64 + t; len = 256; lbase = r0 - n * 64; }
+    const u32x4 zero = (u32x4){0u, 0u, 0u, 0u};
+    const bf16_t* zp = Z + (size_t)(lbase + pos) * NIN + OFF_RX + ch0;
+    r.z0 = (pos - 1 >= 0) ? *(const u32x4*)(zp - NIN) : zero;
+    r.z1 = *(const u32x4*)zp;
+    r.z2 = (pos + 1 < len) ? *(const u32x4*)(zp + NIN) : zero;
+    r.z3 = (pos + 2 < len) ? *(const u32x4*)(zp + 2 * NIN) : zero;
+    r.zg = FINAL ? *(const u32x4*)(Z + (size_t)(r0 + t) * NIN + OFF_RG + ch0) : zero;
+    return r;
+}
 template <bool FINAL>
-__device__ __forceinline__ void rg_item(const Params& p, LAS unsigned char* L, int l, int cid, int head) {
+__device__ __forceinline__ void rg_loop(const Params& p, LAS unsigned char* L, int l, int j0, int G, int nitems) {
+    if (j0 >= nitems) return;
+    const int head = j0 & 3;
     const int tid = tid_opaque(), lane = tid & 63, wave = tid >> 6, r = lane & 31, hi = lane >> 5;
     const bf16_t* Z = (const bf16_t*)(p.ws + WS_A);
     LAS bf16_t* UB = (LAS bf16_t*)(L + R_UB); LAS float* UF = (LAS float*)(L + R_UF); LAS float* AA = (LAS float*)(L + R_AA); LAS float* BX = (LAS float*)(L + R_BX);
-    const int r0 = cid * 64;
-    { const int t = tid >> 3, cq = tid & 7, ch0 = head * 64 + cq * 8;
-      int pos, len, lbase;
-      if (cid < 512) { pos = t; len = 64; lbase = r0; } else { const int n = (cid - 512) & 3; pos = n * 64 + t; len = 256; lbase = r0 - n * 64; }
-      float u[8];
-#pragma unroll
-      for (int i = 0; i < 8; ++i) u[i] = p.in[I_BCONV][l * 256 + ch0 + i];
-#pragma unroll
-      for (int j = 0; j < 4; ++j) { const int pp = pos + j - 1;
-          if (pp >= 0 && pp < len) { const u32x4 zv = *(const u32x4*)(Z + (size_t)(lbase + pp) * NIN + OFF_RX + ch0); const float* wc = p.in[I_WCONV] + ((size_t)l * 4 + j) * 256 + ch0;
-#pragma unroll
-              for (int i = 0; i < 8; ++i) u[i] += wc[i] * BFE(zv, i); } }
-      u32x4 o; o.x = pk2(u[0], u[1]); o.y = pk2(u[2], u[3]); o.z = pk2(u[4], u[5]); o.w = pk2(u[6], u[7]); *(LAS u32x4*)(UB + t * 72 + cq * 8) = o;
-      *(LAS f32x4*)(UF + t * 64 + cq * 8) = (f32x4){u[0], u[1], u[2], u[3]}; *(LAS f32x4*)(UF + t * 64 + cq * 8 + 4) = (f32x4){u[4], u[5], u[6], u[7]}; }
-    __syncthreads();
-    { const int tb = wave & 1, ob = (wave >> 1) & 1, dir = wave >> 2;
-      const bf16_t* WRG = (const bf16_t*)(p.ws + WS_WRG);
-      const bf16_t* bA = WRG + ((((size_t)(l * 2 + dir) * 2 + 0) * 4 + head) * 64 + ob * 32 + r) * 64 + 8 * hi;
-      const bf16_t* bXw = WRG + ((((size_t)(l * 2 + dir) * 2 + 1) * 4 + head) * 64 + ob * 32 + r) * 64 + 8 * hi;
-      const LAS bf16_t* aU = UB + (tb * 32 + r) * 72 + 8 * hi;
-      f32x16 accA = ZERO16, accX = ZERO16; mma64(accA, aU, bA); mma64(accX, aU, bXw);
-      const int ch = ob * 32 + r, gch = head * 64 + ch;
-      const float ba = p.in[I_BRGA][(l * 2 + dir) * 256 + gch], bx_ = p.in[I_BRGX][(l * 2 + dir) * 256 + gch], lam = p.in[I_RGLAM][(l * 2 + dir) * 256 + gch];
-      const float sp = fmaxf(-lam, 0.f) + log1pf(__expf(-fabsf(lam)));
-#pragma unroll
-      for (int reg = 0; reg < 16; ++reg) { const int tt = tb * 32 + ACC_ROW(reg, hi);
-          const float rr = sigmoidf_(accA[reg] + ba), ii = sigmoidf_(accX[reg] + bx_), loga = -8.f * rr * sp, a = __expf(loga), x2 = 2.f * loga;
-          const float om = (x2 > -0.25f) ? -x2 * (1.f + 0.5f * x2 * (1.f + (1.f / 3.f) * x2 * (1.f + 0.25f * x2 * (1.f + 0.2f * x2)))) : 1.f - __expf(x2), mult = __builtin_amdgcn_sqrtf(om);
-          AA[(dir * 64 + tt) * 64 + ch] = a; BX[(dir * 64 + tt) * 64 + ch] = mult * ii * UF[tt * 64 + ch]; } }
-    __syncthreads();
-    if (tid < 128) { const int dir = tid >> 6, ch = tid & 63;
-        if (!FINAL) { float hh = 0.f, P = 1.f;
-#pragma unroll 4
-            for (int s = 0; s < 64; ++s) { const int t = dir ? 63 - s : s; const float a = AA[(dir * 64 + t) * 64 + ch]; hh = a * hh + BX[(dir * 64 + t) * 64 + ch]; P *= a; }
-            float* RGS = (float*)(p.ws + WS_RGS) + (size_t)(((cid * 4 + head) * 2 + dir) * 2) * 64 + ch; RGS[0] = P; RGS[64] = hh;
-        } else { float hh = ((const float*)(p.ws + WS_HST))[(size_t)(cid * 2 + dir) * 256 + head * 64 + ch];
-#pragma unroll 4
-            for (int s = 0; s < 64; ++s) { const int t = dir ? 63 - s : s; hh = AA[(dir * 64 + t) * 64 + ch] * hh + BX[(dir * 64 + t) * 64 + ch]; BX[(dir * 64 + t) * 64 + ch] = hh; } } }
-    __syncthreads();
-    if (FINAL) { const int t = tid >> 3, cq = tid & 7;
-        const u32x4 zg = *(const u32x4*)(Z + (size_t)(r0 + t) * NIN + OFF_RG + head * 64 + cq * 8); float y[8];
-#pragma unroll
-        for (int i = 0; i < 8; ++i) { const float hs = BX[t * 64 + cq * 8 + i] + BX[(64 + t) * 64 + cq * 8 + i], z = BFE(zg, i);
-            const float yy = 0.7978845608028654f * (z + 0.044715f * z * z * z), ge = z * (1.f - __builtin_amdgcn_rcpf(1.f + __expf(2.f * yy))); y[i] = hs * ge; }
-        u32x4 w; w.x = pk2(y[0], y[1]); w.y = pk2(y[2], y[3]); w.z = pk2(y[4], y[5]); w.w = pk2(y[6], y[7]);
-        *(u32x4*)((bf16_t*)(p.ws + WS_HY) + (size_t)(r0 + t) * D + 768 + head * 64 + cq * 8) = w;
-        __syncthreads(); }
+    float bc[8], wc0[8], wc1[8], wc2[8], wc3[8];
+    { const int ch0 = head * 64 + (tid & 7) * 8;
+#pragma unroll
+      for (int i = 0; i < 8; ++i) { bc[i] = p.in[I_BCONV][l * 256 + ch0 + i]; wc0[i] = p.in[I_WCONV][((size_t)l * 4 + 0) * 256 + ch0 + i]; wc1[i] = p.in[I_WCONV][((size_t)l * 4 + 1) * 256 + ch0 + i];
+          wc2[i] = p.in[I_WCONV][((size_t)l * 4 + 2) * 256 + ch0 + i]; wc3[i] = p.in[I_WCONV][((size_t)l * 4 + 3) * 256 + ch0 + i]; } }
+    const int tb = wave & 1, ob = (wave >> 1) & 1, dirw = wave >> 2;
+    bf16x8 fA[4], fX[4];
+    { const bf16_t* WRG = (const bf16_t*)(p.ws + WS_WRG);
+      const bf16_t* bA = WRG + ((((size_t)(l * 2 + dirw) * 2 + 0) * 4 + head) * 64 + ob * 32 + r) * 64 + 8 * hi;
+      const bf16_t* bXw = WRG + ((((size_t)(l * 2 + dirw) * 2 + 1) * 4 + head) * 64 + ob * 32 + r) * 64 + 8 * hi;
+#pragma unroll
+      for (int k = 0; k < 4; ++k) { fA[k] = *(const bf16x8*)(bA + 16 * k); fX[k] = *(const bf16x8*)(bXw + 16 * k); } }
+    const int chw = ob * 32 + r, gch = head * 64 + chw;
+    const float ba = p.in[I_BRGA][(l * 2 + dirw) * 256 + gch], bx_ = p.in[I_BRGX][(l * 2 + dirw) * 256 + gch], lam = p.in[I_RGLAM][(l * 2 + dirw) * 256 + gch];
+    const float sp = fmaxf(-lam, 0.f) + log1pf(__expf(-fabsf(lam)));
+    RgIn cur = rg_load<FINAL>(Z, j0 >> 2, head, tid);
+    for (int j = j0; j < nitems; j += G) {
+        const int cid = j >> 2, r0 = cid * 64;
+        RgIn nxt = cur; if (j + G < nitems) nxt = rg_load<FINAL>(Z, (j + G) >> 2, head, tid);
+        float h0 = 0.f;
+        if (FINAL && tid < 128) h0 = ((const float*)(p.ws + WS_HST))[(size_t)(cid * 2 + (tid >> 6)) * 256 + head * 64 + (tid & 63)];
+        { const int t = tid >> 3, cq = tid & 7; float u[8];
+#pragma unroll
+          for (int i = 0; i < 8; ++i) u[i] = bc[i] + wc0[i] * BFE(cur.z0, i) + wc1[i] * BFE(cur.z1, i) + wc2[i] * BFE(cur.z2, i) + wc3[i] * BFE(cur.z3, i);
+          u32x4 o; o.x = pk2(u[0], u[1]); o.y = pk2(u[2], u[3]); o.z = pk2(u[4], u[5]); o.w = pk2(u[6], u[7]); *(LAS u32x4*)(UB + t * 72 + cq * 8) = o;
+          *(LAS f32x4*)(UF + t * 64 + cq * 8) = (f32x4){u[0], u[1], u[2], u[3]}; *(LAS f32x4*)(UF + t * 64 + cq * 8 + 4) = (f32x4){u[4], u[5], u[6], u[7]}; }
+        __syncthreads();
+        { const LAS bf16_t* aU = UB + (tb * 32 + r) * 72 + 8 * hi;
+          f32x16 accA = ZERO16, accX = ZERO16;
+#pragma unroll
+          for (int k = 0; k < 4; ++k) { const bf16x8 av = ldv(aU + 16 * k); accA = __builtin_amdgcn_mfma_f32_32x32x16_bf16(av, fA[k], accA, 0, 0, 0); accX = __builtin_amdgcn_mfma_f32_32x32x16_bf16(av, fX[k], accX, 0, 0, 0); }
+#pragma unroll
+          for (int reg = 0; reg < 16; ++reg) { const int tt = tb * 32 + ACC_ROW(reg, hi);
+              const float rr = sigmoidf_(accA[reg] + ba), ii = sigmoidf_(accX[reg] + bx_), loga = -8.f * rr * sp, a = __expf(loga), x2 = 2.f * loga;
+              const float om = (x2 > -0.25f) ? -x2 * (1.f + 0.5f * x2 * (1.f + (1.f / 3.f) * x2 * (1.f + 0.25f * x2 * (1.f + 0.2f * x2)))) : 1.f - __expf(x2), mult = __builtin_amdgcn_sqrtf(om);
+              AA[(dirw * 64 + tt) * 64 + chw] = a; BX[(dirw * 64 + tt) * 64 + chw] = mult * ii * UF[tt * 64 + chw]; } }
+        __syncthreads();
+        if (tid < 128) { const int dir = tid >> 6, ch = tid & 63;
+            if (!FINAL) { float hh = 0.f, P = 1.f;
+#pragma unroll 8
+                for (int s = 0; s < 64; ++s) { const int t = dir ? 63 - s : s; const float a = AA[(dir * 64 + t) * 64 + ch]; hh = a * hh + BX[(dir * 64 + t) * 64 + ch]; P *= a; }
+                float* RGS = (float*)(p.ws + WS_RGS) + (size_t)(((cid * 4 + head) * 2 + dir) * 2) * 64 + ch; RGS[0] = P; RGS[64] = hh;
+            } else { float hh = h0;
+#pragma unroll 8
+                for (int s = 0; s < 64; ++s) { const int t = dir ? 63 - s : s; hh = AA[(dir * 64 + t) * 64 + ch] * hh + BX[(dir * 64 + t) * 64 + ch]; BX[(dir * 64 + t) * 64 + ch] = hh; } } }
+        __syncthreads();
+        if (FINAL) { const int t = tid >> 3, cq = tid & 7; float y[8];
+#pragma unroll
+            for (int i = 0; i < 8; ++i) { const float hs = BX[t * 64 + cq * 8 + i] + BX[(64 + t) * 64 + cq * 8 + i], z = BFE(cur.zg, i);
+                const float yy = 0.7978845608028654f * (z + 0.044715f * z * z * z), ge = z * (1.f - __builtin_amdgcn_rcpf(1.f + __expf(2.f * yy))); y[i] = hs * ge; }
+            u32x4 wv; wv.x = pk2(y[0], y[1]); wv.y = pk2(y[2], y[3]); wv.z = pk2(y[4], y[5]); wv.w = pk2(y[6], y[7]);
+            *(u32x4*)((bf16_t*)(p.ws + WS_HY) + (size_t)(r0 + t) * D + 768 + head * 64 + cq * 8) = wv;
+            __syncthreads(); }
+        cur = nxt;
+    }
 }
 __device__ __forceinline__ void rg_r2(const Params& p, int item) {
     const int gid = item * NTHREADS + tid_opaque(), ch = gid & 255, dir = (gid >> 8) & 1, b = gid >> 9, head = ch >> 6, c = ch & 63;
@@ -742,15 +788,15 @@
             case 1: { fourier_tables(L);
                       for (int j = bx; j < 256; j += G) fourier_f1(p, L, j >> 5, (j >> 3) & 3, j & 7);
                       if (!last) for (int j = (bx + 128) % G; j < 128; j += G) fourier_ctx(p, L, j >> 4, (j >> 2) & 3, j & 3);
-                      for (int j = bx; j < NCHUNK * 4; j += G) gla_g1(p, L, l, j >> 2, j & 3);
-                      for (int j = (bx + 128) % G; j < NCHUNK * 4; j += G) rg_item<false>(p, L, l, j >> 2, j & 3); } break;
+                      gla_g1_loop(p, L, l, bx, G, NCHUNK * 4);
+                      rg_loop<false>(p, L, l, (bx + 128) % G, G, NCHUNK * 4); } break;
             case 2: { fourier_tables(L);
                       for (int j = bx; j < 256; j += G) gla_g2(p, j);
                       for (int j = bx; j < 8; j += G) rg_r2(p, j);
                       for (int j = bx; j < 1024; j += G) fourier_f2(p, L, j >> 7, (j >> 5) & 3, j & 31); } break;
             case 3: { const int nG = nchunk * 4;
-                      for (int j = bx; j < nG; j += G) gla_g3(p, L, l, j >> 2, j & 3);
-                      for (int j = (bx + 128) % G; j < nG; j += G) rg_item<true>(p, L, l, j >> 2, j & 3); } break;
+                      gla_g3_loop(p, L, l, bx, G, nG);
+                      rg_loop<true>(p, L, l, (bx + 128) % G, G, nG); } break;
             case 4: { pg8::Gemm g{(const bf16_t*)(ws + WS_HY), (const bf16_t*)(ws + WS_WOUT) + (size_t)l * D * D, mrows, D, D}; pg8::StaticOrder S; S.init(mrows, D, G, bx);
                       pg8::EpiF32 E{(float*)(ws + WS_B), D}; pg8::gemm_phase<pg8::EpiF32, pg8::StaticOrder, true, true>(L, g, S, E); } break;
             case 5: break;
```
